# Performance work log

Hardware: AMD Instinct MI355X
Metric: run time of the kernel (lower is better)

The kernel has to match this reference:

```python
"""One inference step of a 4-layer hybrid autoregressive decoder trunk (post-norm DeepNorm).

Layer i uses token mixer (i mod 3): 0 = multi-scale causal pooling mixer, 1 = gated DeltaNet
(short causal conv on q/k/v, per-head decay, chunked delta rule), 2 = retention (RetNet,
multi-scale per-head decay, chunkwise recurrent). Every layer is followed by a dense SwiGLU FFN.
Each sublayer: x <- LayerNorm(alpha * x + sublayer(x)), alpha = (2*DEPTH)**0.25.

Inputs:
  x_prompt       (BATCH, SEQ, D_MODEL)            new sequences, positions 0..SEQ-1
  x_sample       (DEC_BATCH, DEC_SEQ, D_MODEL)    new tokens at positions PAST_LEN..
  state_pool     (N_POOL_LAYERS, DEC_BATCH, POOL_BUF, D_MODEL)        last 15 pooling-mixer input rows
  state_gdn_conv (N_GDN_LAYERS, DEC_BATCH, GDN_CONV-1, GDN_CONV_CH)   last 3 pre-conv q/k/v rows
  state_gdn      (N_GDN_LAYERS, DEC_BATCH, GDN_HEADS, GDN_DK, GDN_DV) delta-rule state
  state_ret      (N_RET_LAYERS, DEC_BATCH, RET_HEADS, RET_DK, RET_DV) retention state
  followed by the weights.
Output tuple:
  (y_prompt (BATCH, SEQ, D_MODEL), y_sample (DEC_BATCH, DEC_SEQ, D_MODEL),
   new_pool_prompt (N_POOL_LAYERS, BATCH, POOL_BUF, D_MODEL), new_pool_sample (N_POOL_LAYERS, DEC_BATCH, POOL_BUF, D_MODEL),
   new_gdn_conv_prompt (N_GDN_LAYERS, BATCH, 3, GDN_CONV_CH), new_gdn_conv_sample (N_GDN_LAYERS, DEC_BATCH, 3, GDN_CONV_CH),
   new_gdn_prompt (N_GDN_LAYERS, BATCH, H, DK, DV), new_gdn_sample (N_GDN_LAYERS, DEC_BATCH, H, DK, DV),
   new_ret_prompt (N_RET_LAYERS, BATCH, H, DK, DV_R), new_ret_sample (N_RET_LAYERS, DEC_BATCH, H, DK, DV_R))
"""
import math
import jax, jax.numpy as jnp
from jax import lax

D_MODEL = 1024
BATCH = 8
SEQ = 2048
DEPTH = 4
DEC_BATCH = 128
DEC_SEQ = 1
PAST_LEN = 16384

N_MIXERS = 3
N_POOL_LAYERS = (DEPTH + 2) // 3
N_GDN_LAYERS = (DEPTH + 1) // 3
N_RET_LAYERS = DEPTH // 3

POOL_WINDOWS = (2, 4, 8, 16)
N_POOL_GROUPS = len(POOL_WINDOWS)
POOL_GROUP = D_MODEL // N_POOL_GROUPS
POOL_BUF = max(POOL_WINDOWS) - 1

GDN_HEADS = 8
GDN_DK = D_MODEL // GDN_HEADS
GDN_DV = D_MODEL // GDN_HEADS
GDN_CONV = 4
GDN_CONV_CH = GDN_HEADS * (2 * GDN_DK + GDN_DV)
GDN_IN = GDN_CONV_CH + GDN_HEADS * GDN_DV + 2 * GDN_HEADS

RET_HEADS = 8
RET_DK = D_MODEL // RET_HEADS
RET_DV = 2 * RET_DK
RET_IN = 2 * RET_HEADS * RET_DK + 2 * RET_HEADS * RET_DV
ROPE_BASE = 10000.0

D_FF = -(-8 * D_MODEL // (3 * 256)) * 256
CHUNK = 64
DN_ALPHA = (2 * DEPTH) ** 0.25
DN_BETA = (8 * DEPTH) ** -0.25
LN_EPS = 1e-5
RMS_EPS = 1e-6


F32 = jnp.float32


def chunk_len(T):
    return CHUNK if T % CHUNK == 0 else T


def layer_norm(x, g, b):
    x32 = x.astype(F32)
    mu = jnp.mean(x32, -1, keepdims=True)
    var = jnp.mean(jnp.square(x32 - mu), -1, keepdims=True)
    return ((x32 - mu) * lax.rsqrt(var + LN_EPS) * g.astype(F32) + b.astype(F32)).astype(x.dtype)


def swiglu(x, w13, w2):
    a, b = jnp.split(x @ w13, 2, axis=-1)
    return (jax.nn.silu(a) * b) @ w2


def l2norm(x):
    return x * lax.rsqrt(jnp.sum(x * x, -1, keepdims=True) + RMS_EPS)


def rope(x, pos):
    half = x.shape[-1] // 2
    freqs = ROPE_BASE ** (-jnp.arange(half, dtype=F32) / half)
    ang = pos[:, None] * freqs[None, :]
    cos = jnp.cos(ang)[None, :, None, :]
    sin = jnp.sin(ang)[None, :, None, :]
    x1, x2 = x[..., :half], x[..., half:]
    return jnp.concatenate([x1 * cos - x2 * sin, x1 * sin + x2 * cos], axis=-1)


def pool_mixer(x, buf, n_valid, w, scale):
    T = x.shape[1]
    P = POOL_BUF
    ext = jnp.concatenate([buf.astype(x.dtype), x], axis=1)
    c = jnp.pad(jnp.cumsum(ext.astype(F32), axis=1), ((0, 0), (1, 0), (0, 0)))
    t = jnp.arange(T)
    means = []
    for gi, win in enumerate(POOL_WINDOWS):
        lo, hi = gi * POOL_GROUP, (gi + 1) * POOL_GROUP
        s = c[:, P + 1:P + 1 + T, lo:hi] - c[:, P + 1 - win:P + 1 - win + T, lo:hi]
        cnt = jnp.minimum(t + 1 + n_valid, win).astype(F32)
        means.append(s / cnt[None, :, None])
    pooled = jnp.concatenate(means, axis=-1) - x.astype(F32)
    B = x.shape[0]
    pg = pooled.reshape(B, T, N_POOL_GROUPS, POOL_GROUP)
    out = jnp.einsum('btgc,gcd->btgd', pg, w.astype(F32)).reshape(B, T, D_MODEL)
    return (out * scale.astype(F32)).astype(x.dtype), ext[:, -P:]


def causal_conv(u, buf, w):
    T = u.shape[1]
    ext = jnp.concatenate([buf.astype(u.dtype), u], axis=1)
    y = ext[:, 0:T] * w[0]
    for j in range(1, GDN_CONV):
        y = y + ext[:, j:j + T] * w[j]
    return jax.nn.silu(y), ext[:, -(GDN_CONV - 1):]


def gated_delta_rule(q, k, v, g, beta, S0):
    B, T, H, dk = q.shape
    dv = v.shape[-1]
    C = chunk_len(T)
    N = T // C

    def blocks(a):
        a = jnp.moveaxis(a, 2, 1)
        return a.reshape((B, H, N, C) + a.shape[3:])

    q, k, v, g, beta = blocks(q), blocks(k), blocks(v), blocks(g), blocks(beta)
    gc = jnp.cumsum(g, axis=-1)
    lower = jnp.tril(jnp.ones((C, C), bool))
    strict = jnp.tril(jnp.ones((C, C), bool), -1)
    diff = gc[..., :, None] - gc[..., None, :]
    decay = jnp.where(lower, jnp.exp(jnp.where(lower, diff, 0.0)), 0.0)
    kb = k * beta[..., None]
    Lm = jnp.where(strict, jnp.einsum('bhnid,bhnjd->bhnij', kb, k) * decay, 0.0)
    eye = jnp.eye(C, dtype=F32)
    Tinv = lax.linalg.triangular_solve(eye + Lm, jnp.broadcast_to(eye, Lm.shape),
                                       left_side=True, lower=True, unit_diagonal=True)
    u = jnp.einsum('bhnij,bhnje->bhnie', Tinv, v * beta[..., None])
    wk = jnp.einsum('bhnij,bhnjd->bhnid', Tinv, kb * jnp.exp(gc)[..., None])
    attn = jnp.einsum('bhnid,bhnjd->bhnij', q, k) * decay
    qg = q * jnp.exp(gc)[..., None]
    kg = k * jnp.exp(gc[..., -1:] - gc)[..., None]
    glast = jnp.exp(gc[..., -1])
    xs = tuple(jnp.moveaxis(a, 2, 0) for a in (u, wk, attn, qg, kg, glast))

    def step(S, xn):
        u_n, w_n, a_n, qg_n, kg_n, gl_n = xn
        v_new = u_n - jnp.einsum('bhcd,bhde->bhce', w_n, S)
        o_n = jnp.einsum('bhcd,bhde->bhce', qg_n, S) + jnp.einsum('bhij,bhje->bhie', a_n, v_new)
        S = S * gl_n[..., None, None] + jnp.einsum('bhcd,bhce->bhde', kg_n, v_new)
        return S, o_n

    S, o = lax.scan(step, S0, xs)
    o = jnp.moveaxis(o, 0, 2).reshape(B, H, T, dv)
    return jnp.moveaxis(o, 1, 2), S


def gdn_mixer(x, conv_buf, S0, w_in, conv_w, a_log, dt_bias, norm_g, w_out):
    B, T, _ = x.shape
    H, dk, dv = GDN_HEADS, GDN_DK, GDN_DV
    proj = x @ w_in
    qkv, new_buf = causal_conv(proj[..., :GDN_CONV_CH], conv_buf, conv_w)
    o1 = GDN_CONV_CH + H * dv
    z = proj[..., GDN_CONV_CH:o1].astype(F32)
    b_logit = proj[..., o1:o1 + H].astype(F32)
    a_in = proj[..., o1 + H:].astype(F32)
    qkv = qkv.astype(F32)
    q = l2norm(qkv[..., :H * dk].reshape(B, T, H, dk)) * dk ** -0.5
    k = l2norm(qkv[..., H * dk:2 * H * dk].reshape(B, T, H, dk))
    v = qkv[..., 2 * H * dk:].reshape(B, T, H, dv)
    beta = jax.nn.sigmoid(b_logit)
    g = -jnp.exp(a_log.astype(F32)) * jax.nn.softplus(a_in + dt_bias.astype(F32))
    o, S = gated_delta_rule(q, k, v, g, beta, S0.astype(F32))
    o = o * lax.rsqrt(jnp.mean(o * o, -1, keepdims=True) + RMS_EPS) * norm_g.astype(F32)
    o = (o.reshape(B, T, H * dv) * jax.nn.silu(z)).astype(x.dtype)
    return o @ w_out, new_buf, S.astype(S0.dtype)


def retention(q, k, v, S0):
    B, T, H, dk = q.shape
    dv = v.shape[-1]
    C = chunk_len(T)
    N = T // C
    lg = jnp.log(1.0 - 2.0 ** (-5.0 - jnp.arange(H, dtype=F32)))
    idx = jnp.arange(C, dtype=F32)
    diff = idx[:, None] - idx[None, :]
    decay = jnp.where(diff >= 0, jnp.exp(jnp.maximum(diff, 0.0)[None] * lg[:, None, None]), 0.0)
    xi = jnp.exp((idx + 1.0)[None, :] * lg[:, None])
    zeta = jnp.exp((C - 1.0 - idx)[None, :] * lg[:, None])
    gC = jnp.exp(C * lg)

    def blocks(a):
        a = jnp.moveaxis(a, 2, 1)
        return a.reshape((B, H, N, C) + a.shape[3:])

    q, k, v = blocks(q), blocks(k), blocks(v)
    attn = jnp.einsum('bhnid,bhnjd->bhnij', q, k) * decay[:, None]
    inner = jnp.einsum('bhnij,bhnje->bhnie', attn, v)
    qx = q * xi[:, None, :, None]
    kz = k * zeta[:, None, :, None]
    xs = tuple(jnp.moveaxis(a, 2, 0) for a in (inner, qx, kz, v))

    def step(S, xn):
        in_n, qx_n, kz_n, v_n = xn
        o_n = in_n + jnp.einsum('bhcd,bhde->bhce', qx_n, S)
        S = gC[:, None, None] * S + jnp.einsum('bhcd,bhce->bhde', kz_n, v_n)
        return S, o_n

    S, o = lax.scan(step, S0, xs)
    o = jnp.moveaxis(o, 0, 2).reshape(B, H, T, dv)
    return jnp.moveaxis(o, 1, 2), S


def retention_mixer(x, S0, pos0, w_in, w_out):
    B, T, _ = x.shape
    H, dk, dv = RET_HEADS, RET_DK, RET_DV
    proj = (x @ w_in).astype(F32)
    q = proj[..., :H * dk].reshape(B, T, H, dk)
    k = proj[..., H * dk:2 * H * dk].reshape(B, T, H, dk)
    v = proj[..., 2 * H * dk:2 * H * dk + H * dv].reshape(B, T, H, dv)
    gate = proj[..., 2 * H * dk + H * dv:]
    pos = pos0 + jnp.arange(T, dtype=F32)
    q = rope(q, pos)
    k = rope(k, pos) * dk ** -0.5
    o, S = retention(q, k, v, S0.astype(F32))
    mu = jnp.mean(o, -1, keepdims=True)
    var = jnp.mean(jnp.square(o - mu), -1, keepdims=True)
    o = (o - mu) * lax.rsqrt(var + LN_EPS)
    o = (jax.nn.silu(gate) * o.reshape(B, T, H * dv)).astype(x.dtype)
    return o @ w_out, S.astype(S0.dtype)


def trunk(x, pool_buf, pool_valid, conv_buf, gdn_S, ret_S, pos0,
          pool_w, pool_scale, gdn_w_in, gdn_conv_w, gdn_a_log, gdn_dt_bias, gdn_norm_g, gdn_w_out,
          ret_w_in, ret_w_out, ffn_w13, ffn_w2, ln_g, ln_b):
    new_pool, new_conv, new_gdn, new_ret = [], [], [], []
    for i in range(DEPTH):
        kind, j = i % N_MIXERS, i // N_MIXERS
        if kind == 0:
            mix, nb = pool_mixer(x, pool_buf[j], pool_valid, pool_w[j], pool_scale[j])
            new_pool.append(nb)
        elif kind == 1:
            mix, nc, ns = gdn_mixer(x, conv_buf[j], gdn_S[j], gdn_w_in[j], gdn_conv_w[j], gdn_a_log[j],
                                    gdn_dt_bias[j], gdn_norm_g[j], gdn_w_out[j])
            new_conv.append(nc)
            new_gdn.append(ns)
        else:
            mix, ns = retention_mixer(x, ret_S[j], pos0, ret_w_in[j], ret_w_out[j])
            new_ret.append(ns)
        x = layer_norm(DN_ALPHA * x + mix, ln_g[i, 0], ln_b[i, 0])
        x = layer_norm(DN_ALPHA * x + swiglu(x, ffn_w13[i], ffn_w2[i]), ln_g[i, 1], ln_b[i, 1])
    return x, jnp.stack(new_pool), jnp.stack(new_conv), jnp.stack(new_gdn), jnp.stack(new_ret)


def setup_inputs(seed: int = 0) -> dict:
    key = jax.random.key(seed)
    ks = jax.random.split(key, 20)

    def nrm(k, shape, s):
        return jax.random.normal(k, shape, F32) * s

    x_prompt = nrm(ks[0], (BATCH, SEQ, D_MODEL), 1.0)
    x_sample = nrm(ks[1], (DEC_BATCH, DEC_SEQ, D_MODEL), 1.0)
    state_pool = nrm(ks[2], (N_POOL_LAYERS, DEC_BATCH, POOL_BUF, D_MODEL), 1.0)
    state_gdn_conv = nrm(ks[3], (N_GDN_LAYERS, DEC_BATCH, GDN_CONV - 1, GDN_CONV_CH), 1.0)
    state_gdn = nrm(ks[4], (N_GDN_LAYERS, DEC_BATCH, GDN_HEADS, GDN_DK, GDN_DV), GDN_DK ** -0.5)
    state_ret = nrm(ks[5], (N_RET_LAYERS, DEC_BATCH, RET_HEADS, RET_DK, RET_DV), 0.1)
    pool_w = nrm(ks[6], (N_POOL_LAYERS, N_POOL_GROUPS, POOL_GROUP, POOL_GROUP), POOL_GROUP ** -0.5 * DN_BETA)
    pool_scale = 1.0 + nrm(ks[7], (N_POOL_LAYERS, D_MODEL), 0.05)
    gdn_w_in = nrm(ks[8], (N_GDN_LAYERS, D_MODEL, GDN_IN), D_MODEL ** -0.5)
    gdn_conv_w = nrm(ks[9], (N_GDN_LAYERS, GDN_CONV, GDN_CONV_CH), GDN_CONV ** -0.5)
    gdn_a_log = jnp.log(jax.random.uniform(ks[10], (N_GDN_LAYERS, GDN_HEADS), F32, 1.0, 16.0))
    dt = jnp.exp(jax.random.uniform(ks[11], (N_GDN_LAYERS, GDN_HEADS), F32, math.log(1e-3), math.log(1e-1)))
    gdn_dt_bias = dt + jnp.log(-jnp.expm1(-dt))
    gdn_norm_g = 1.0 + nrm(ks[12], (N_GDN_LAYERS, GDN_DV), 0.05)
    gdn_w_out = nrm(ks[13], (N_GDN_LAYERS, GDN_HEADS * GDN_DV, D_MODEL), (GDN_HEADS * GDN_DV) ** -0.5 * DN_BETA)
    ret_w_in = nrm(ks[14], (N_RET_LAYERS, D_MODEL, RET_IN), D_MODEL ** -0.5)
    ret_w_out = nrm(ks[15], (N_RET_LAYERS, RET_HEADS * RET_DV, D_MODEL), (RET_HEADS * RET_DV) ** -0.5 * DN_BETA)
    ffn_w13 = nrm(ks[16], (DEPTH, D_MODEL, 2 * D_FF), D_MODEL ** -0.5)
    ffn_w2 = nrm(ks[17], (DEPTH, D_FF, D_MODEL), D_FF ** -0.5 * DN_BETA)
    ln_g = 1.0 + nrm(ks[18], (DEPTH, 2, D_MODEL), 0.05)
    ln_b = nrm(ks[19], (DEPTH, 2, D_MODEL), 0.02)
    return {'x_prompt': x_prompt, 'x_sample': x_sample,
            'state_pool': state_pool, 'state_gdn_conv': state_gdn_conv,
            'state_gdn': state_gdn, 'state_ret': state_ret,
            'pool_w': pool_w, 'pool_scale': pool_scale,
            'gdn_w_in': gdn_w_in, 'gdn_conv_w': gdn_conv_w, 'gdn_a_log': gdn_a_log,
            'gdn_dt_bias': gdn_dt_bias, 'gdn_norm_g': gdn_norm_g, 'gdn_w_out': gdn_w_out,
            'ret_w_in': ret_w_in, 'ret_w_out': ret_w_out,
            'ffn_w13': ffn_w13, 'ffn_w2': ffn_w2, 'ln_g': ln_g, 'ln_b': ln_b}


def reference(x_prompt, x_sample, state_pool, state_gdn_conv, state_gdn, state_ret,
              pool_w, pool_scale, gdn_w_in, gdn_conv_w, gdn_a_log, gdn_dt_bias, gdn_norm_g, gdn_w_out,
              ret_w_in, ret_w_out, ffn_w13, ffn_w2, ln_g, ln_b):
    pool0 = jnp.zeros((N_POOL_LAYERS, BATCH, POOL_BUF, D_MODEL), x_prompt.dtype)
    conv0 = jnp.zeros((N_GDN_LAYERS, BATCH, GDN_CONV - 1, GDN_CONV_CH), x_prompt.dtype)
    gdn0 = jnp.zeros((N_GDN_LAYERS, BATCH, GDN_HEADS, GDN_DK, GDN_DV), state_gdn.dtype)
    ret0 = jnp.zeros((N_RET_LAYERS, BATCH, RET_HEADS, RET_DK, RET_DV), state_ret.dtype)
    y_prompt, pool_p, conv_p, gdn_p, ret_p = trunk(
        x_prompt, pool0, 0, conv0, gdn0, ret0, 0,
        pool_w, pool_scale, gdn_w_in, gdn_conv_w, gdn_a_log, gdn_dt_bias, gdn_norm_g, gdn_w_out,
        ret_w_in, ret_w_out, ffn_w13, ffn_w2, ln_g, ln_b)
    y_sample, pool_s, conv_s, gdn_s, ret_s = trunk(
        x_sample, state_pool, min(PAST_LEN, POOL_BUF), state_gdn_conv, state_gdn, state_ret, PAST_LEN,
        pool_w, pool_scale, gdn_w_in, gdn_conv_w, gdn_a_log, gdn_dt_bias, gdn_norm_g, gdn_w_out,
        ret_w_in, ret_w_out, ffn_w13, ffn_w2, ln_g, ln_b)
    return (y_prompt, y_sample, pool_p, pool_s, conv_p, conv_s, gdn_p, gdn_s, ret_p, ret_s)
```

## Files before the change

kernel.hip:

```cpp
#include <hip/hip_runtime.h>
#include <hip/hip_cooperative_groups.h>
#include <cstdio>
namespace cg = cooperative_groups;

#ifndef N_LAUNCHES
#define N_LAUNCHES 1
#endif

#ifndef PH_MASK
#define PH_MASK 0x7ffff
#endif
#define EN(x) (((PH_MASK) >> (x)) & 1)
#define LAS __attribute__((address_space(3)))
typedef unsigned short bf16_t;
typedef short bf16x8 __attribute__((ext_vector_type(8)));
typedef float f32x4 __attribute__((ext_vector_type(4)));
typedef float f32x2 __attribute__((ext_vector_type(2)));
typedef unsigned u32x4 __attribute__((ext_vector_type(4)));
typedef unsigned u32x2 __attribute__((ext_vector_type(2)));

constexpr int D = 1024, NB = 8, T = 2048, MPR = NB * T, NS = 128, MR = MPR + NS, MP = 16640;
constexpr int DFF = 2816, GIN = 4112, GINP = 4352, RIN = 6144, PBUF = 15, CCH = 3072;
constexpr float DN_ALPHA = 1.6817928305074290f;
constexpr float LN_EPS = 1e-5f, RMS_EPS = 1e-6f;
constexpr int NPH = 20;
constexpr int LDS_BYTES = 147456;

constexpr size_t O_YP = 0;
constexpr size_t O_YS = O_YP + (size_t)MPR * D;
constexpr size_t O_PP = O_YS + (size_t)NS * D;
constexpr size_t O_PS = O_PP + (size_t)2 * NB * PBUF * D;
constexpr size_t O_CP = O_PS + (size_t)2 * NS * PBUF * D;
constexpr size_t O_CS = O_CP + (size_t)NB * 3 * CCH;
constexpr size_t O_GP = O_CS + (size_t)NS * 3 * CCH;
constexpr size_t O_GS = O_GP + (size_t)NB * 8 * 128 * 128;
constexpr size_t O_RP = O_GS + (size_t)NS * 8 * 128 * 128;
constexpr size_t O_RS = O_RP + (size_t)NB * 8 * 128 * 256;
constexpr size_t O_END = O_RS + (size_t)NS * 8 * 128 * 256;

constexpr size_t al256(size_t x) { return (x + 255) & ~(size_t)255; }
constexpr size_t WS_STATS = 0;
constexpr size_t NCFOLD = 4 * 5632 + GINP + RIN;
constexpr size_t WS_C1 = al256(WS_STATS + (size_t)8 * MP * 32 * 4);
constexpr size_t WS_C2 = al256(WS_C1 + NCFOLD * 4);
constexpr size_t WS_ZERO_END = al256(WS_C2 + NCFOLD * 4);
constexpr size_t WS_WPOOL = WS_ZERO_END;
constexpr size_t WS_W13 = al256(WS_WPOOL + (size_t)2 * 4 * 256 * 256 * 2);
constexpr size_t WS_W2 = al256(WS_W13 + (size_t)4 * 5632 * 1024 * 2);
constexpr size_t WS_WGI = al256(WS_W2 + (size_t)4 * 1024 * 2816 * 2);
constexpr size_t WS_WGO = al256(WS_WGI + (size_t)GINP * 1024 * 2);
constexpr size_t WS_WRI = al256(WS_WGO + (size_t)1024 * 1024 * 2);
constexpr size_t WS_WRO = al256(WS_WRI + (size_t)RIN * 1024 * 2);
constexpr size_t WS_ROPE = al256(WS_WRO + (size_t)1024 * 2048 * 2);
constexpr size_t WS_YA = al256(WS_ROPE + (size_t)2049 * 64 * 2 * 4);
constexpr size_t WS_YB = al256(WS_YA + (size_t)MP * D * 2);
constexpr size_t WS_O = al256(WS_YB + (size_t)MP * D * 2);
constexpr size_t WS_PROJS = al256(WS_O + (size_t)MP * 2048 * 2);
constexpr size_t WS_BIG = al256(WS_PROJS + (size_t)MP * 16 * 4);
constexpr size_t WS_GAT = al256(WS_BIG + (size_t)MP * RIN * 2);
constexpr size_t WS_GGL = al256(WS_GAT + (size_t)2048 * 64 * 64 * 2);
constexpr size_t WS_END = al256(WS_GGL + (size_t)2048 * 4);
constexpr size_t WS_GWK = WS_YA;
constexpr size_t WS_GQG = WS_O + (size_t)MP * D * 2;
constexpr size_t WS_GKG = WS_BIG + (size_t)MP * 4096 * 2;
constexpr size_t WS_GU = WS_GKG + (size_t)2048 * 64 * 128 * 2;
static_assert((size_t)2048 * 64 * 128 * 2 <= (size_t)MP * D * 2, "gdn scratch");
static_assert(WS_GU + (size_t)2048 * 64 * 128 * 2 <= WS_BIG + (size_t)MP * RIN * 2, "gdn scratch");

struct Params { const float* in[20]; float* out; unsigned char* ws; int ph_lo, ph_hi; };
constexpr int PTAB_OFF = 144 * 1024 - 256;
struct Ctx {
    const unsigned __attribute__((address_space(3)))* tab;
    __device__ __forceinline__ unsigned long long raw(int i) const {
        const unsigned lo = __builtin_amdgcn_readfirstlane(tab[2 * i]), hi = __builtin_amdgcn_readfirstlane(tab[2 * i + 1]);
        return ((unsigned long long)hi << 32) | lo; }
    __device__ __forceinline__ const float* in(int i) const { return (const float*)raw(i); }
    __device__ __forceinline__ float* out() const { return (float*)raw(20); }
    __device__ __forceinline__ unsigned char* ws() const { return (unsigned char*)raw(21); }
};

__device__ __forceinline__ unsigned cvt_pk_bf16(float lo, float hi) { unsigned r; asm("v_cvt_pk_bf16_f32 %0, %1, %2" : "=v"(r) : "v"(lo), "v"(hi)); return r; }
__device__ __forceinline__ float bf_lo(unsigned w) { return __uint_as_float(w << 16); }
__device__ __forceinline__ float bf_hi(unsigned w) { return __uint_as_float(w & 0xffff0000u); }
__device__ __forceinline__ float bf2f(bf16_t b) { return __uint_as_float(((unsigned)b) << 16); }
__device__ __forceinline__ bf16_t f2bf(float f) { return (bf16_t)(cvt_pk_bf16(f, 0.f) & 0xffffu); }
__device__ __forceinline__ float fsigmoid(float x) { return __builtin_amdgcn_rcpf(1.0f + __expf(-x)); }
__device__ __forceinline__ float fsilu(float x) { return x * fsigmoid(x); }
__device__ __forceinline__ int opaque_tid() { int t = threadIdx.x; asm volatile("" : "+v"(t)); return t; }
__device__ __forceinline__ float wave_sum(float v) {
#pragma unroll
    for (int o = 32; o >= 1; o >>= 1) v += __shfl_xor(v, o);
    return v;
}
__device__ __forceinline__ void ln_finish(float s, float q, float& mu, float& rstd) {
    mu = s * (1.0f / 1024.0f);
    const float var = fmaxf(q * (1.0f / 1024.0f) - mu * mu, 0.f);
    rstd = rsqrtf(var + LN_EPS);
}
__device__ __forceinline__ void ln_stats(const float* st, int r, float& mu, float& rstd) {
    const f32x4* sp = (const f32x4*)(st + 32 * (size_t)r);
    float s = 0.f, q = 0.f;
#pragma unroll
    for (int i = 0; i < 8; ++i) { const f32x4 v = sp[i]; s += v.x; q += v.y; s += v.z; q += v.w; }
    ln_finish(s, q, mu, rstd);
}
__device__ __forceinline__ void ln_stats4(const float* st, int r, int fq, float& mu, float& rstd) {
    const f32x4* sp = (const f32x4*)(st + 32 * (size_t)r) + 2 * fq;
    const f32x4 v0 = sp[0], v1 = sp[1];
    float s = (v0.x + v0.z) + (v1.x + v1.z), q = (v0.y + v0.w) + (v1.y + v1.w);
    s += __shfl_xor(s, 16); q += __shfl_xor(q, 16); s += __shfl_xor(s, 32); q += __shfl_xor(q, 32);
    ln_finish(s, q, mu, rstd);
}

namespace pg8 {
constexpr int BM = 256, BK = 64, HALF = 128, HTB = HALF * BK * 2, STAGE_BYTES = 8 * HTB, NXCD = 8, WGM = 8;
__device__ __forceinline__ int lds_byte(int r, int c) { const int st = (r >> 4) * 2 + (c >> 5), rr = r & 15, cc = c & 31, ob = rr * 64 + cc * 2; return st * 1024 + (ob ^ (((ob >> 9) & 1) << 5)); }
__device__ __forceinline__ void stage_rc(int b, int& R, int& C) { const int st = b / 1024, sb = b % 1024, swz = sb ^ (((sb >> 9) & 1) << 5); R = (st >> 1) * 16 + swz / 64; C = (st & 1) * 32 + (swz % 64) / 2; }
__device__ __forceinline__ int perm32(int rho) { const int n = rho >> 4, i = rho & 15; return 8 * (i >> 2) + 4 * n + (i & 3); }

struct Unit { int pm, pn; };
struct Gemm { const bf16_t* A; const bf16_t* Bt; int lda, K, nM, nN, apn; };

struct StaticOrder {
    int nM, nN, nwg, G, c;
    __device__ void init(int nM_, int nN_, int G_, int c_) { nM = nM_; nN = nN_; nwg = nM * nN; G = G_; c = c_; }
    __device__ bool next(int i, Unit& u) const {
        const long L = (long)i * G + c; if (L >= nwg) return false;
        int wgid = (int)L; { const int q = nwg / NXCD, r = nwg % NXCD, xcd = wgid % NXCD, off = wgid / NXCD; wgid = (xcd < r ? xcd * (q + 1) : r * (q + 1) + (xcd - r) * q) + off; }
        const int nig = WGM * nN, gid = wgid / nig, fm = gid * WGM, gsz = (nM - fm) < WGM ? (nM - fm) : WGM;
        u.pm = fm + ((wgid % nig) % gsz); u.pn = (wgid % nig) / gsz; return true;
    }
};

template <class Epi>
__device__ __forceinline__ void gemm_phase(LAS unsigned char* lds, const Gemm g, const StaticOrder& S, const Epi& E) {
    int tid_ = threadIdx.x; asm volatile("" : "+v"(tid_));
    const int tid = tid_, wid = __builtin_amdgcn_readfirstlane(tid >> 6), lane = tid & 63, wr = wid >> 2, wc = wid & 3, fr = lane & 15, fq = lane >> 4;
    const int K = g.K, nt = K / BK;
    unsigned voffA[2], voffB[2];
#pragma unroll
    for (int i = 0; i < 2; ++i) { int R, C; stage_rc(tid * 16 + i * 8192, R, C); const int Rb = (R & ~31) + perm32(R & 31);
        voffA[i] = (unsigned)(R * g.lda + C) * 2u; voffB[i] = (unsigned)(Rb * K + C) * 2u; }
    const size_t kstep = (size_t)(BK * 2);
    const size_t hstepA = (size_t)HALF * g.lda * 2, hstepB = (size_t)HALF * K * 2;
    const size_t tstepA = 2 * hstepA, tstepB = 2 * hstepB;
    const unsigned ldsw = (unsigned)wid * 1024u;
    const int aoff = lds_byte(wr * 64 + fr, fq * 8), boff = lds_byte(wc * 32 + fr, fq * 8);
#define PG8_SA(b, h) (((b) * 2 + (h)) * HTB)
#define PG8_SB(b, h) ((4 + (b) * 2 + (h)) * HTB)
#define PG8_STAGE(bufoff, gbase, voff) do { _Pragma("unroll") for (int _i = 0; _i < 2; ++_i) \
        __builtin_amdgcn_global_load_lds((const unsigned*)((const char*)(gbase) + (voff)[_i]), (LAS unsigned*)(lds + (bufoff) + ldsw + _i * 8192), 16, 0, 0); } while (0)
#define PG8_LDA(dst, b, h) do { _Pragma("unroll") for (int m = 0; m < 4; ++m) _Pragma("unroll") for (int k = 0; k < 2; ++k) dst[m][k] = *(const LAS bf16x8*)(lds + PG8_SA(b, h) + aoff + m * 2048 + k * 1024); } while (0)
#define PG8_LDB(dst, b, h) do { _Pragma("unroll") for (int n = 0; n < 2; ++n) _Pragma("unroll") for (int k = 0; k < 2; ++k) dst[n][k] = *(const LAS bf16x8*)(lds + PG8_SB(b, h) + boff + n * 2048 + k * 1024); } while (0)
#define PG8_MMA(ai, bj, At, Bt) do { __builtin_amdgcn_s_setprio(1); _Pragma("unroll") for (int m = 0; m < 4; ++m) _Pragma("unroll") for (int n = 0; n < 2; ++n) _Pragma("unroll") for (int k = 0; k < 2; ++k) \
        acc[ai][bj][m][n] = __builtin_amdgcn_mfma_f32_16x16x32_bf16(Bt[n][k], At[m][k], acc[ai][bj][m][n], 0, 0, 0); __builtin_amdgcn_s_setprio(0); } while (0)
#define PG8_WAIT_V(n) asm volatile("s_waitcnt vmcnt(" #n ")" ::: "memory")
#define PG8_WAIT_L(n) asm volatile("s_waitcnt lgkmcnt(" #n ")" ::: "memory")
#define PG8_BAR __builtin_amdgcn_s_barrier()
#define PG8_SCHED __builtin_amdgcn_sched_barrier(0)
    Unit cur, nxt; int ui = 0;
    if (!S.next(0, cur)) return;
    f32x4 acc[2][2][4][2];
#pragma unroll
    for (int a = 0; a < 2; ++a)
#pragma unroll
        for (int b = 0; b < 2; ++b)
#pragma unroll
            for (int m = 0; m < 4; ++m)
#pragma unroll
                for (int n = 0; n < 2; ++n) acc[a][b][m][n] = (f32x4){0.f, 0.f, 0.f, 0.f};
    bf16x8 At[4][2], B0[2][2], B1[2][2];
    const char* cA = (const char*)g.A + (size_t)cur.pm * tstepA + (size_t)cur.pn * g.apn; const char* cB = (const char*)g.Bt + (size_t)cur.pn * tstepB;
    PG8_STAGE(PG8_SB(0, 0), cB, voffB); PG8_STAGE(PG8_SA(0, 0), cA, voffA); PG8_STAGE(PG8_SB(0, 1), cB + hstepB, voffB); PG8_STAGE(PG8_SA(0, 1), cA + hstepA, voffA);
    if (wr == 1) PG8_BAR;
    PG8_WAIT_V(4); PG8_BAR;
    PG8_STAGE(PG8_SB(1, 0), cB + kstep, voffB); PG8_STAGE(PG8_SA(1, 0), cA + kstep, voffA); PG8_STAGE(PG8_SB(1, 1), cB + hstepB + kstep, voffB);
    PG8_WAIT_V(6); PG8_BAR;
    for (;;) {
        const bool has_next = S.next(ui + 1, nxt);
        const char* nA = has_next ? (const char*)g.A + (size_t)nxt.pm * tstepA + (size_t)nxt.pn * g.apn : cA; const char* nB = has_next ? (const char*)g.Bt + (size_t)nxt.pn * tstepB : cB;
        for (int t = 0; t < nt; t += 2) {
            const bool last = (t == nt - 2);
            const char* a1 = cA + (size_t)(t + 1) * kstep;
            const char* a2 = last ? nA : cA + (size_t)(t + 2) * kstep; const char* b2 = last ? nB : cB + (size_t)(t + 2) * kstep;
            const char* a3 = a2 + kstep; const char* b3 = b2 + kstep;
            PG8_LDB(B0, 0, 0); PG8_SCHED; PG8_LDA(At, 0, 0); PG8_STAGE(PG8_SA(1, 1), a1 + hstepA, voffA);
            PG8_WAIT_L(8); PG8_BAR; PG8_WAIT_L(0); PG8_MMA(0, 0, At, B0); PG8_BAR; PG8_SCHED;
            PG8_LDB(B1, 0, 1); PG8_STAGE(PG8_SB(0, 0), b2, voffB);
            PG8_BAR; PG8_WAIT_L(0); PG8_MMA(0, 1, At, B1); PG8_BAR;
            PG8_LDA(At, 0, 1); PG8_STAGE(PG8_SA(0, 0), a2, voffA);
            PG8_BAR; PG8_WAIT_L(0); PG8_MMA(1, 0, At, B0); PG8_BAR; PG8_SCHED;
            PG8_STAGE(PG8_SB(0, 1), b2 + hstepB, voffB);
            PG8_WAIT_V(6); PG8_BAR; PG8_MMA(1, 1, At, B1); PG8_BAR;
            PG8_LDB(B0, 1, 0); PG8_SCHED; PG8_LDA(At, 1, 0); PG8_STAGE(PG8_SA(0, 1), a2 + hstepA, voffA);
            PG8_WAIT_L(8); PG8_BAR; PG8_WAIT_L(0); PG8_MMA(0, 0, At, B0); PG8_BAR; PG8_SCHED;
            PG8_LDB(B1, 1, 1); PG8_STAGE(PG8_SB(1, 0), b3, voffB);
            PG8_BAR; PG8_WAIT_L(0); PG8_MMA(0, 1, At, B1); PG8_BAR;
            PG8_LDA(At, 1, 1); PG8_STAGE(PG8_SA(1, 0), a3, voffA);
            PG8_BAR; PG8_WAIT_L(0); PG8_MMA(1, 0, At, B0); PG8_BAR; PG8_SCHED;
            PG8_STAGE(PG8_SB(1, 1), b3 + hstepB, voffB);
            PG8_WAIT_V(6); PG8_BAR; PG8_MMA(1, 1, At, B1); PG8_BAR;
        }
        E(acc, cur, wr, wc, fr, fq);
        if (!has_next) break;
#pragma unroll
        for (int a = 0; a < 2; ++a)
#pragma unroll
            for (int b = 0; b < 2; ++b)
#pragma unroll
                for (int m = 0; m < 4; ++m)
#pragma unroll
                    for (int n = 0; n < 2; ++n) acc[a][b][m][n] = (f32x4){0.f, 0.f, 0.f, 0.f};
        cur = nxt; cA = nA; cB = nB; ++ui;
    }
    PG8_WAIT_V(0);
    if (wr == 0) PG8_BAR;
    PG8_BAR;
#undef PG8_SA
#undef PG8_SB
#undef PG8_STAGE
#undef PG8_LDA
#undef PG8_LDB
#undef PG8_MMA
#undef PG8_WAIT_V
#undef PG8_WAIT_L
#undef PG8_BAR
#undef PG8_SCHED
}
}

enum { E_RES_IN = 0, E_RES_LN = 1, E_SWIGLU = 2, E_GDN = 3, E_RET = 4 };
template <int MODE> struct Epi {
    const float* st_in; const float* c1; const float* c2;
    const float* xp; const float* xs;
    const bf16_t* yprev; const float* lg; const float* lb;
    const float* cscale;
    float* st_out; bf16_t* yout;
    bf16_t* ob; float* of; const float* rope;
    __device__ __forceinline__ void operator()(const f32x4 (&acc)[2][2][4][2], const pg8::Unit& u, int wr, int wc, int fr, int fq) const {
        const int rowb = u.pm * 256 + wr * 64 + fr;
        const int colb = u.pn * 256 + wc * 32 + 8 * fq;
#pragma unroll
        for (int ai = 0; ai < 2; ++ai)
#pragma unroll
            for (int m = 0; m < 4; ++m) {
                const int r = rowb + ai * 128 + m * 16;
                float mu = 0.f, rstd = 1.f;
                if constexpr (MODE != E_RES_IN) ln_stats4(st_in, r, fq, mu, rstd);
                if constexpr (MODE < 2) {
                    float s = 0.f, q = 0.f;
#pragma unroll
                    for (int bj = 0; bj < 2; ++bj) {
                        const int c0 = colb + bj * 128;
                        f32x4 x0, x1;
                        if constexpr (MODE == E_RES_IN) {
                            const float* src = (u.pm < MPR / 256 ? xp + (size_t)r * D : xs + (size_t)(r - MPR < NS ? r - MPR : NS - 1) * D);
                            x0 = *(const f32x4*)(src + c0); x1 = *(const f32x4*)(src + c0 + 4);
                        } else {
                            const u32x4 w = *(const u32x4*)(yprev + (size_t)r * D + c0);
                            x0 = (f32x4){bf_lo(w.x), bf_hi(w.x), bf_lo(w.y), bf_hi(w.y)}; x1 = (f32x4){bf_lo(w.z), bf_hi(w.z), bf_lo(w.w), bf_hi(w.w)};
                            x0 = (x0 - mu) * rstd * *(const f32x4*)(lg + c0) + *(const f32x4*)(lb + c0); x1 = (x1 - mu) * rstd * *(const f32x4*)(lg + c0 + 4) + *(const f32x4*)(lb + c0 + 4);
                        }
                        f32x4 a0 = acc[ai][bj][m][0], a1 = acc[ai][bj][m][1];
                        if (cscale) { a0 *= *(const f32x4*)(cscale + c0); a1 *= *(const f32x4*)(cscale + c0 + 4); }
                        const f32x4 y0 = x0 * DN_ALPHA + a0, y1 = x1 * DN_ALPHA + a1;
                        u32x4 o; o.x = cvt_pk_bf16(y0[0], y0[1]); o.y = cvt_pk_bf16(y0[2], y0[3]); o.z = cvt_pk_bf16(y1[0], y1[1]); o.w = cvt_pk_bf16(y1[2], y1[3]);
                        *(u32x4*)(yout + (size_t)r * D + c0) = o;
                        s += (y0[0] + y0[1]) + (y0[2] + y0[3]) + (y1[0] + y1[1]) + (y1[2] + y1[3]);
                        q += (y0[0] * y0[0] + y0[1] * y0[1]) + (y0[2] * y0[2] + y0[3] * y0[3]) + (y1[0] * y1[0] + y1[1] * y1[1]) + (y1[2] * y1[2] + y1[3] * y1[3]);
                    }
                    s += __shfl_xor(s, 16); s += __shfl_xor(s, 32); q += __shfl_xor(q, 16); q += __shfl_xor(q, 32);
                    if (fq == 0) *(f32x2*)(st_out + 32 * (size_t)r + 2 * (u.pn * 4 + wc)) = (f32x2){s, q};
                } else {
#pragma unroll
                    for (int bj = 0; bj < 2; ++bj) {
                        const int c0 = colb + bj * 128;
                        const f32x4 h0 = (acc[ai][bj][m][0] - *(const f32x4*)(c1 + c0) * mu) * rstd + *(const f32x4*)(c2 + c0), h1 = (acc[ai][bj][m][1] - *(const f32x4*)(c1 + c0 + 4) * mu) * rstd + *(const f32x4*)(c2 + c0 + 4);
                        if constexpr (MODE == E_SWIGLU) {
                            u32x2 o; o.x = cvt_pk_bf16(fsilu(h0[0]) * h0[1], fsilu(h0[2]) * h0[3]); o.y = cvt_pk_bf16(fsilu(h1[0]) * h1[1], fsilu(h1[2]) * h1[3]);
                            *(u32x2*)(ob + (size_t)r * DFF + (c0 >> 1)) = o;
                        } else if constexpr (MODE == E_GDN) {
                            if (c0 < 4096) {
                                u32x4 o; o.x = cvt_pk_bf16(h0[0], h0[1]); o.y = cvt_pk_bf16(h0[2], h0[3]); o.z = cvt_pk_bf16(h1[0], h1[1]); o.w = cvt_pk_bf16(h1[2], h1[3]);
                                *(u32x4*)(ob + (size_t)r * 4096 + c0) = o;
                            } else if (c0 < GIN) {
                                *(f32x4*)(of + (size_t)r * 16 + (c0 - 4096)) = h0; *(f32x4*)(of + (size_t)r * 16 + (c0 - 4096) + 4) = h1;
                            }
                        } else {
                            if (u.pn < 8) {
                                const int pidx = r < MPR ? (r & (T - 1)) : T;
                                const int hb = c0 & ~127, i0 = (c0 & 127) >> 1;
                                const f32x4 t0 = *(const f32x4*)(rope + ((size_t)pidx * 64 + i0) * 2), t1 = *(const f32x4*)(rope + ((size_t)pidx * 64 + i0) * 2 + 4);
                                const float sc = c0 >= 1024 ? 0.088388347648318f : 1.0f;
                                const float a0 = (h0[0] * t0[0] - h0[1] * t0[1]) * sc, a1 = (h0[2] * t0[2] - h0[3] * t0[3]) * sc, a2 = (h1[0] * t1[0] - h1[1] * t1[1]) * sc, a3 = (h1[2] * t1[2] - h1[3] * t1[3]) * sc;
                                const float e0 = (h0[0] * t0[1] + h0[1] * t0[0]) * sc, e1 = (h0[2] * t0[3] + h0[3] * t0[2]) * sc, e2 = (h1[0] * t1[1] + h1[1] * t1[0]) * sc, e3 = (h1[2] * t1[3] + h1[3] * t1[2]) * sc;
                                u32x2 o1, o2; o1.x = cvt_pk_bf16(a0, a1); o1.y = cvt_pk_bf16(a2, a3); o2.x = cvt_pk_bf16(e0, e1); o2.y = cvt_pk_bf16(e2, e3);
                                *(u32x2*)(ob + (size_t)r * RIN + hb + i0) = o1; *(u32x2*)(ob + (size_t)r * RIN + hb + 64 + i0) = o2;
                            } else {
                                u32x4 o; o.x = cvt_pk_bf16(h0[0], h0[1]); o.y = cvt_pk_bf16(h0[2], h0[3]); o.z = cvt_pk_bf16(h1[0], h1[1]); o.w = cvt_pk_bf16(h1[2], h1[3]);
                                *(u32x4*)(ob + (size_t)r * RIN + c0) = o;
                            }
                        }
                    }
                }
                asm volatile("" ::: "memory");
            }
    }
};

template <int MAP  >
__device__ __forceinline__ int map_col(int j) {
    if (MAP == 1) return 2 * (j % DFF) + (j / DFF);
    if (MAP == 2) { if (j < 2048) { const int hb = j & ~127, d = j & 127; return hb + 2 * (d & 63) + (d >> 6); } }
    return j;
}
template <int MAP>
__device__ __forceinline__ void transpose_tile(int tid, LAS float* tile, const float* __restrict__ src, int Nsrc, int K, int k0, int j0, bf16_t* __restrict__ dst,
                                               const float* __restrict__ g, const float* __restrict__ b, float& s1, float& s2) {
#pragma unroll
    for (int p = 0; p < 2; ++p) {
        const int idx = tid + p * 512, kk = idx >> 4, j4 = (idx & 15) * 4;
        f32x4 v = (f32x4){0.f, 0.f, 0.f, 0.f};
        if (j0 + j4 < Nsrc) v = *(const f32x4*)(src + (size_t)(k0 + kk) * Nsrc + j0 + j4);
        tile[kk * 65 + j4 + 0] = v[0]; tile[kk * 65 + j4 + 1] = v[1]; tile[kk * 65 + j4 + 2] = v[2]; tile[kk * 65 + j4 + 3] = v[3];
    }
    __syncthreads();
    const int jj = tid >> 3, kc = tid & 7, j = j0 + jj;
    const int n = map_col<MAP>(j);
    unsigned w[4];
#pragma unroll
    for (int e = 0; e < 4; ++e) {
        const int ka = kc * 8 + 2 * e;
        const float v0 = tile[ka * 65 + jj], v1 = tile[(ka + 1) * 65 + jj];
        float g0 = 1.f, g1 = 1.f;
        if (g) { g0 = g[k0 + ka]; g1 = g[k0 + ka + 1]; }
        w[e] = cvt_pk_bf16(v0 * g0, v1 * g1);
        if (g) { s1 += bf_lo(w[e]) + bf_hi(w[e]); s2 += b[k0 + ka] * v0 + b[k0 + ka + 1] * v1; }
    }
    if (j < Nsrc) { u32x4 o; o.x = w[0]; o.y = w[1]; o.z = w[2]; o.w = w[3]; *(u32x4*)(dst + (size_t)n * K + k0 + kc * 8) = o; }
    __syncthreads();
}
template <int MAP>
__device__ __forceinline__ void fold_strip(int tid, LAS float* tile, const float* __restrict__ src, int Nsrc, int j0, bf16_t* __restrict__ dst,
                                           const float* __restrict__ g, const float* __restrict__ b, float* c1, float* c2) {
    float s1 = 0.f, s2 = 0.f;
    for (int kt = 0; kt < 16; ++kt) transpose_tile<MAP>(tid, tile, src, Nsrc, 1024, kt * 64, j0, dst, g, b, s1, s2);
    s1 += __shfl_xor(s1, 1); s1 += __shfl_xor(s1, 2); s1 += __shfl_xor(s1, 4);
    s2 += __shfl_xor(s2, 1); s2 += __shfl_xor(s2, 2); s2 += __shfl_xor(s2, 4);
    const int j = j0 + (tid >> 3);
    if ((tid & 7) == 0 && j < Nsrc) { const int n = map_col<MAP>(j); c1[n] = s1; c2[n] = s2; }
}

template <int LAYER>
__device__ __forceinline__ f32x2 pool_x(const float* xin, const bf16_t* y, const float* st, const f32x2 g2, const f32x2 b2, int r, int c) {
    if constexpr (LAYER == 0) { return *(const f32x2*)(xin + (size_t)r * D + c); }
    else { float mu, rstd; ln_stats(st, r, mu, rstd); const unsigned w = *(const unsigned*)(y + (size_t)r * D + c); f32x2 v; v.x = (bf_lo(w) - mu) * rstd * g2.x + b2.x; v.y = (bf_hi(w) - mu) * rstd * g2.y + b2.y; return v; }
}
template <int LAYER>
__device__ void pool_stencil_phase(const Ctx& p, int li  , const bf16_t* y, const float* st, const float* lg, const float* lb, bf16_t* apool) {
    const int tid = opaque_tid(), c = tid * 2;
    const int win = 2 << (c >> 8);
    f32x2 g2 = (f32x2){1.f, 1.f}, b2 = (f32x2){0.f, 0.f};
    if constexpr (LAYER != 0) { g2 = *(const f32x2*)(lg + c); b2 = *(const f32x2*)(lb + c); }
    const float* xp = p.in(0);
    float* out = p.out();
    for (int item = blockIdx.x; item < NB * 64; item += gridDim.x) {
        const int b = item >> 6, t0 = (item & 63) * 32, rb = b * T;
        f32x2 s = (f32x2){0.f, 0.f};
        for (int j = 1; j < win; ++j) if (t0 - j >= 0) { const f32x2 v = pool_x<LAYER>(xp, y, st, g2, b2, rb + t0 - j, c); s += v; }
        for (int t = t0; t < t0 + 32; ++t) {
            const f32x2 xv = pool_x<LAYER>(xp, y, st, g2, b2, rb + t, c);
            s += xv;
            const float inv = 1.0f / (float)(t + 1 < win ? t + 1 : win);
            const f32x2 pv = s * inv - xv;
            *(unsigned*)(apool + (size_t)(rb + t) * D + c) = cvt_pk_bf16(pv.x, pv.y);
            if (t >= T - PBUF) *(f32x2*)(out + O_PP + ((size_t)(li * NB + b) * PBUF + (t - (T - PBUF))) * D + c) = xv;
            if (t - win + 1 >= 0) { const f32x2 v = pool_x<LAYER>(xp, y, st, g2, b2, rb + t - win + 1, c); s -= v; }
        }
    }
    const float* spool = p.in(2) + (size_t)li * NS * PBUF * D;
    for (int i = blockIdx.x; i < NS; i += gridDim.x) {
        f32x2 xv;
        if constexpr (LAYER == 0) xv = *(const f32x2*)(p.in(1) + (size_t)i * D + c); else xv = pool_x<LAYER>(nullptr, y, st, g2, b2, MPR + i, c);
        f32x2 s = xv;
        for (int j = 1; j < win; ++j) s += *(const f32x2*)(spool + ((size_t)i * PBUF + (PBUF - j)) * D + c);
        const f32x2 pv = s * (1.0f / (float)win) - xv;
        *(unsigned*)(apool + (size_t)(MPR + i) * D + c) = cvt_pk_bf16(pv.x, pv.y);
        float* dst = out + O_PS + ((size_t)(li * NS + i) * PBUF) * D + c;
        for (int q = 0; q < PBUF - 1; ++q) *(f32x2*)(dst + (size_t)q * D) = *(const f32x2*)(spool + ((size_t)i * PBUF + q + 1) * D + c);
        *(f32x2*)(dst + (size_t)(PBUF - 1) * D) = xv;
    }
}

__device__ void prep_phase(const Ctx& p, LAS unsigned char* lds) {
    LAS float* tile = (LAS float*)lds;
    unsigned char* ws = p.ws();
    const int G = gridDim.x, bid = blockIdx.x, tid = opaque_tid();
    float* c1 = (float*)(ws + WS_C1); float* c2 = (float*)(ws + WS_C2);
    const float* ln_g = p.in(18); const float* ln_b = p.in(19);
    float d1 = 0.f, d2 = 0.f;
    for (int t = bid; t < 4 * 88 + 65 + 96; t += G) {
        if (t < 352) { const int mi = t / 88, jt = t % 88;
            fold_strip<1>(tid, tile, p.in(16) + (size_t)mi * 1024 * 5632, 5632, jt * 64, (bf16_t*)(ws + WS_W13) + (size_t)mi * 5632 * 1024, ln_g + (size_t)(mi * 2) * D, ln_b + (size_t)(mi * 2) * D, c1 + mi * 5632, c2 + mi * 5632); }
        else if (t < 352 + 65) { fold_strip<0>(tid, tile, p.in(8), GIN, (t - 352) * 64, (bf16_t*)(ws + WS_WGI), ln_g + 1 * D, ln_b + 1 * D, c1 + 4 * 5632, c2 + 4 * 5632); }
        else { fold_strip<2>(tid, tile, p.in(14), RIN, (t - 417) * 64, (bf16_t*)(ws + WS_WRI), ln_g + 3 * D, ln_b + 3 * D, c1 + 4 * 5632 + GINP, c2 + 4 * 5632 + GINP); }
    }
    for (int t = bid; t < 8 * 16; t += G) { const int mi = t >> 4, tt = t & 15;
        transpose_tile<0>(tid, tile, p.in(6) + (size_t)mi * 65536, 256, 256, (tt >> 2) * 64, (tt & 3) * 64, (bf16_t*)(ws + WS_WPOOL) + (size_t)mi * 65536, nullptr, nullptr, d1, d2); }
    for (int t = bid; t < 4 * 44 * 16; t += G) { const int mi = t / 704, tt = t % 704, kt = tt / 16, jt = tt % 16;
        transpose_tile<0>(tid, tile, p.in(17) + (size_t)mi * 2816 * 1024, 1024, 2816, kt * 64, jt * 64, (bf16_t*)(ws + WS_W2) + (size_t)mi * 1024 * 2816, nullptr, nullptr, d1, d2); }
    for (int t = bid; t < 16 * 16; t += G) { const int kt = t / 16, jt = t % 16;
        transpose_tile<0>(tid, tile, p.in(13), 1024, 1024, kt * 64, jt * 64, (bf16_t*)(ws + WS_WGO), nullptr, nullptr, d1, d2); }
    for (int t = bid; t < 32 * 16; t += G) { const int kt = t / 16, jt = t % 16;
        transpose_tile<0>(tid, tile, p.in(15), 1024, 2048, kt * 64, jt * 64, (bf16_t*)(ws + WS_WRO), nullptr, nullptr, d1, d2); }
    for (size_t i = (size_t)bid * 512 + tid; i < (size_t)(GINP - GIN) * 1024 / 8; i += (size_t)G * 512) ((u32x4*)((bf16_t*)(ws + WS_WGI) + (size_t)GIN * 1024))[i] = (u32x4){0u, 0u, 0u, 0u};
    float* rope = (float*)(ws + WS_ROPE);
    for (int e = bid * 512 + tid; e < 2049 * 64; e += G * 512) {
        const int i = e & 63, pi = e >> 6; const double pos = pi < T ? (double)pi : 16384.0;
        const double freq = exp(-(double)i * (9.210340371976184 / 64.0));
        const double rev = pos * freq * 0.15915494309189535; const float fr = (float)(rev - floor(rev));
        rope[2 * e] = __builtin_amdgcn_cosf(fr); rope[2 * e + 1] = __builtin_amdgcn_sinf(fr);
    }
    pool_stencil_phase<0>(p, 0, nullptr, nullptr, nullptr, nullptr, (bf16_t*)(ws + WS_O));
}

typedef short s16x4 __attribute__((ext_vector_type(4)));
typedef __bf16 bf16v2 __attribute__((ext_vector_type(2)));
__device__ __forceinline__ unsigned pkbf(float lo, float hi) { bf16v2 v = {(__bf16)lo, (__bf16)hi}; return __builtin_bit_cast(unsigned, v); }
#define MFMA16(a, b, c) __builtin_amdgcn_mfma_f32_16x16x32_bf16((a), (b), (c), 0, 0, 0)
__device__ __forceinline__ bf16x8 tr_frag(LAS const unsigned char* img, int pitch, int k0, int c0, int lane) {
    const int i16 = lane & 15;
    LAS const unsigned char* a = img + (k0 + 8 * (lane >> 4) + (i16 >> 2)) * pitch + (c0 + 4 * (i16 & 3)) * 2;
    const s16x4 lo = __builtin_amdgcn_ds_read_tr16_b64_v4i16((LAS s16x4*)a);
    const s16x4 hi = __builtin_amdgcn_ds_read_tr16_b64_v4i16((LAS s16x4*)(a + 4 * pitch));
    return __builtin_shufflevector(lo, hi, 0, 1, 2, 3, 4, 5, 6, 7);
}
__device__ __forceinline__ bf16x8 row_frag(LAS const unsigned char* img, int pitch, int r0, int k0, int lane) {
    return *(LAS const bf16x8*)(img + (r0 + (lane & 15)) * pitch + (k0 + 8 * (lane >> 4)) * 2);
}
__device__ __forceinline__ bf16x8 row_frag_perm(LAS const unsigned char* img, int pitch, int r0, int k0, int lane) {
    LAS const unsigned char* a = img + (r0 + (lane & 15)) * pitch + (k0 + 4 * (lane >> 4)) * 2;
    const s16x4 lo = *(LAS const s16x4*)a, hi = *(LAS const s16x4*)(a + 32);
    return __builtin_shufflevector(lo, hi, 0, 1, 2, 3, 4, 5, 6, 7);
}
__device__ __forceinline__ bf16x8 pack_acc_pair(const f32x4& x, const f32x4& y) {
    u32x4 w; w.x = pkbf(x[0], x[1]); w.y = pkbf(x[2], x[3]); w.z = pkbf(y[0], y[1]); w.w = pkbf(y[2], y[3]);
    return __builtin_bit_cast(bf16x8, w);
}


__device__ void gdn_phase_a(const Ctx& p, LAS unsigned char* lds) {
    constexpr int PQ = 272, PX = 144, LP = 68;
    unsigned char* ws = p.ws();
    const bf16_t* PROJ = (const bf16_t*)(ws + WS_BIG); const float* PROJS = (const float*)(ws + WS_PROJS);
    bf16_t* GWK = (bf16_t*)(ws + WS_GWK); bf16_t* GQG = (bf16_t*)(ws + WS_GQG); bf16_t* GKG = (bf16_t*)(ws + WS_GKG); bf16_t* GU = (bf16_t*)(ws + WS_GU);
    bf16_t* GAT = (bf16_t*)(ws + WS_GAT); float* GGL = (float*)(ws + WS_GGL);
    LAS unsigned char* Kr = lds; LAS unsigned char* Qr = Kr + 64 * PQ; LAS unsigned char* VB = Qr + 64 * PQ; LAS unsigned char* KE = VB + 64 * PQ;
    LAS float* Lf = (LAS float*)(KE + 64 * PQ); LAS unsigned char* Xr = (LAS unsigned char*)(Lf + 64 * LP);
    LAS float* cw = (LAS float*)(Xr + 64 * PX); LAS float* gcs = cw + 4 * 384; LAS float* bet = gcs + 64;
    const int tid = opaque_tid(), lane = tid & 63, wid = __builtin_amdgcn_readfirstlane(tid >> 6), kg = lane >> 4, l15 = lane & 15;
    const int lrow = tid >> 3, lseg = tid & 7;
    const float* convw = p.in(9);
    for (int grp = blockIdx.x; grp < 256; grp += gridDim.x) {
        const int bh = grp >> 2, b = bh >> 3, h = bh & 7;
        __syncthreads();
        for (int i = tid; i < 4 * 384; i += 512) { const int j = i / 384, ch = i - j * 384; cw[i] = convw[j * CCH + (ch >> 7) * 1024 + h * 128 + (ch & 127)]; }
        const float Aneg = -__expf(p.in(10)[h]), dtb = p.in(11)[h];
        for (int e = 0; e < 8; ++e) {
            const int n = (grp & 3) * 8 + e, item = bh * 32 + n, row0 = b * T + n * 64, tseq = n * 64 + lrow;
            float xv[3][16];
            __syncthreads();
#pragma unroll
            for (int part = 0; part < 3; ++part)
#pragma unroll
                for (int gs = 0; gs < 2; ++gs) {
                    const int ch0 = lseg * 16 + gs * 8, gcol = part * 1024 + h * 128 + ch0;
                    float a[8];
#pragma unroll
                    for (int q = 0; q < 8; ++q) a[q] = 0.f;
#pragma unroll
                    for (int j = 0; j < 4; ++j) {
                        if (tseq - 3 + j >= 0) {
                            const u32x4 x = *(const u32x4*)(PROJ + (size_t)(row0 + lrow - 3 + j) * 4096 + gcol);
                            const f32x4 w0 = *(LAS const f32x4*)(cw + j * 384 + part * 128 + ch0), w1 = *(LAS const f32x4*)(cw + j * 384 + part * 128 + ch0 + 4);
                            a[0] += w0[0] * bf_lo(x.x); a[1] += w0[1] * bf_hi(x.x); a[2] += w0[2] * bf_lo(x.y); a[3] += w0[3] * bf_hi(x.y);
                            a[4] += w1[0] * bf_lo(x.z); a[5] += w1[1] * bf_hi(x.z); a[6] += w1[2] * bf_lo(x.w); a[7] += w1[3] * bf_hi(x.w);
                        }
                    }
#pragma unroll
                    for (int q = 0; q < 8; ++q) xv[part][gs * 8 + q] = fsilu(a[q]);
                }
            float sq = 0.f, sk = 0.f;
#pragma unroll
            for (int q = 0; q < 16; ++q) { sq += xv[0][q] * xv[0][q]; sk += xv[1][q] * xv[1][q]; }
            sq += __shfl_xor(sq, 1); sq += __shfl_xor(sq, 2); sq += __shfl_xor(sq, 4); sk += __shfl_xor(sk, 1); sk += __shfl_xor(sk, 2); sk += __shfl_xor(sk, 4);
            const float qn = rsqrtf(sq + RMS_EPS) * 0.088388347648318f, kn = rsqrtf(sk + RMS_EPS);
            if (wid == 0) {
                const size_t r2 = (size_t)(row0 + lane);
                const float x = PROJS[r2 * 16 + 8 + h] + dtb; const float sp = x > 20.f ? x : log1pf(__expf(x));
                float g = Aneg * sp;
#pragma unroll
                for (int o = 1; o < 64; o <<= 1) { const float t = __shfl_up(g, o); if (lane >= o) g += t; }
                gcs[lane] = g; bet[lane] = fsigmoid(PROJS[r2 * 16 + h]);
            }
            __syncthreads();
            {
                const float gcr = gcs[lrow], gcl = gcs[63], br = bet[lrow];
                const float eg = __expf(gcr), egl = __expf(gcl - gcr);
                if (tid == 0) GGL[item] = __expf(gcl);
#pragma unroll
                for (int gs = 0; gs < 2; ++gs) {
                    u32x4 wq, wk_, wv, we, wqg, wkg;
                    unsigned* pq = (unsigned*)&wq; unsigned* pk = (unsigned*)&wk_; unsigned* pv = (unsigned*)&wv; unsigned* pe = (unsigned*)&we; unsigned* pqg = (unsigned*)&wqg; unsigned* pkg = (unsigned*)&wkg;
#pragma unroll
                    for (int q2 = 0; q2 < 4; ++q2) {
                        const float q0 = xv[0][gs * 8 + 2 * q2] * qn, q1 = xv[0][gs * 8 + 2 * q2 + 1] * qn, k0 = xv[1][gs * 8 + 2 * q2] * kn, k1 = xv[1][gs * 8 + 2 * q2 + 1] * kn;
                        const float v0 = xv[2][gs * 8 + 2 * q2], v1 = xv[2][gs * 8 + 2 * q2 + 1];
                        pq[q2] = pkbf(q0, q1); pk[q2] = pkbf(k0, k1); pv[q2] = pkbf(v0 * br, v1 * br); pe[q2] = pkbf(k0 * br * eg, k1 * br * eg);
                        pqg[q2] = pkbf(q0 * eg, q1 * eg); pkg[q2] = pkbf(k0 * egl, k1 * egl);
                    }
                    const int off = lrow * PQ + (lseg * 16 + gs * 8) * 2;
                    *(LAS u32x4*)(Qr + off) = wq; *(LAS u32x4*)(Kr + off) = wk_; *(LAS u32x4*)(VB + off) = wv; *(LAS u32x4*)(KE + off) = we;
                    const size_t go = ((size_t)item * 64 + lrow) * 128 + lseg * 16 + gs * 8;
                    *(u32x4*)(GQG + go) = wqg; *(u32x4*)(GKG + go) = wkg;
                }
            }
            __syncthreads();
            for (int u = wid; u < 16; u += 8) {
                const int it = u >> 2, jt = u & 3, i = it * 16 + l15, j0 = jt * 16 + 4 * kg;
                u32x2 ao = (u32x2){0u, 0u};
                if (jt <= it) {
                    f32x4 kk = (f32x4){0.f, 0.f, 0.f, 0.f}, qk = kk;
#pragma unroll
                    for (int ks = 0; ks < 4; ++ks) { const bf16x8 a = row_frag(Kr, PQ, jt * 16, ks * 32, lane);
                        kk = MFMA16(a, row_frag(Kr, PQ, it * 16, ks * 32, lane), kk); qk = MFMA16(a, row_frag(Qr, PQ, it * 16, ks * 32, lane), qk); }
                    const float gi = gcs[i], bi = bet[i];
                    float lv[4], av[4];
#pragma unroll
                    for (int r = 0; r < 4; ++r) { const int j = j0 + r; const float dec = i >= j ? __expf(gi - gcs[j]) : 0.f; lv[r] = i > j ? bi * kk[r] * dec : 0.f; av[r] = qk[r] * dec; }
                    *(LAS f32x4*)(Lf + i * LP + j0) = (f32x4){lv[0], lv[1], lv[2], lv[3]};
                    ao.x = pkbf(av[0], av[1]); ao.y = pkbf(av[2], av[3]);
                }
                *(u32x2*)(GAT + ((size_t)item * 64 + i) * 64 + j0) = ao;
            }
            __syncthreads();
            if (wid == 0) {
                float x[64];
                int ln = lane; asm volatile("" : "+v"(ln));
                LAS const float* Lb = Lf; asm volatile("" : "+v"(Lb));
                LAS unsigned char* Xb = Xr + ln * 2; asm volatile("" : "+v"(Xb));
#pragma unroll
                for (int i = 0; i < 64; ++i) x[i] = 0.f;
#pragma unroll
                for (int i = 0; i < 64; ++i) {
                    float a0 = ln == i ? 1.f : 0.f, a1 = 0.f;
#pragma unroll
                    for (int j4 = 0; j4 < (i + 3) / 4; ++j4) { const f32x4 l = *(LAS const f32x4*)(Lb + i * LP + 4 * j4);
                        a0 -= l[0] * x[4 * j4]; a1 -= l[1] * x[4 * j4 + 1]; a0 -= l[2] * x[4 * j4 + 2]; a1 -= l[3] * x[4 * j4 + 3]; }
                    x[i] = a0 + a1;
                    *(LAS bf16_t*)(Xb + i * PX) = (bf16_t)(pkbf(x[i], 0.f) & 0xffffu);
                }
            }
            __syncthreads();
            for (int t8 = 0; t8 < 8; ++t8) {
                const int tile = wid + 8 * t8, kind = tile >> 5, ct = (tile >> 2) & 7, it = tile & 3;
                f32x4 acc = (f32x4){0.f, 0.f, 0.f, 0.f};
#pragma unroll
                for (int ks = 0; ks < 2; ++ks) acc = MFMA16(tr_frag(kind ? KE : VB, PQ, ks * 32, ct * 16, lane), row_frag(Xr, PX, it * 16, ks * 32, lane), acc);
                u32x2 o; o.x = pkbf(acc[0], acc[1]); o.y = pkbf(acc[2], acc[3]);
                *(u32x2*)((kind ? GWK : GU) + ((size_t)item * 64 + it * 16 + l15) * 128 + ct * 16 + 4 * kg) = o;
            }
        }
    }
}

__device__ void gdn_phase_b(const Ctx& p, LAS unsigned char* lds) {
    constexpr int PQ = 272, PA = 144;
    unsigned char* ws = p.ws();
    const bf16_t* PROJ = (const bf16_t*)(ws + WS_BIG); const float* PROJS = (const float*)(ws + WS_PROJS); bf16_t* O = (bf16_t*)(ws + WS_O);
    const int tid = opaque_tid(), lane = tid & 63, wid = __builtin_amdgcn_readfirstlane(tid >> 6), kg = lane >> 4, l15 = lane & 15;
    const int G = gridDim.x, bid = blockIdx.x;
    const float* norm_g = p.in(12);
    const int n_prompt = (G > 64) ? 64 : 0;
    if (bid < n_prompt) {
        const bf16_t* GWK = (const bf16_t*)(ws + WS_GWK); const bf16_t* GQG = (const bf16_t*)(ws + WS_GQG); const bf16_t* GKG = (const bf16_t*)(ws + WS_GKG); const bf16_t* GU = (const bf16_t*)(ws + WS_GU);
        const bf16_t* GAT = (const bf16_t*)(ws + WS_GAT); const float* GGL = (const float*)(ws + WS_GGL);
        LAS unsigned char* Wk = lds; LAS unsigned char* Qg = Wk + 64 * PQ; LAS unsigned char* Kg = Qg + 64 * PQ; LAS unsigned char* Vn = Kg + 64 * PQ; LAS unsigned char* At = Vn + 64 * PQ;
        LAS float* part = (LAS float*)(At + 64 * PA);
        const int b = bid >> 3, h = bid & 7, lrow = tid >> 3, lseg = tid & 7;
        f32x4 S[8];
#pragma unroll
        for (int dt = 0; dt < 8; ++dt) S[dt] = (f32x4){0.f, 0.f, 0.f, 0.f};
        const f32x4 ng = *(const f32x4*)(norm_g + wid * 16 + 4 * kg);
        u32x4 rw[2], rqg[2], rkg[2], rat; u32x2 ru[4], rz[4]; float gl;
#define GDN_LOAD(n) do { const size_t it_ = (size_t)(bid * 32 + (n)); const size_t go_ = (it_ * 64 + lrow) * 128 + lseg * 16; \
            rw[0] = *(const u32x4*)(GWK + go_); rw[1] = *(const u32x4*)(GWK + go_ + 8); rqg[0] = *(const u32x4*)(GQG + go_); rqg[1] = *(const u32x4*)(GQG + go_ + 8); \
            rkg[0] = *(const u32x4*)(GKG + go_); rkg[1] = *(const u32x4*)(GKG + go_ + 8); rat = *(const u32x4*)(GAT + (it_ * 64 + lrow) * 64 + lseg * 8); gl = GGL[it_]; \
            _Pragma("unroll") for (int it2 = 0; it2 < 4; ++it2) { ru[it2] = *(const u32x2*)(GU + (it_ * 64 + it2 * 16 + l15) * 128 + wid * 16 + 4 * kg); \
                rz[it2] = *(const u32x2*)(PROJ + (size_t)(b * T + (n) * 64 + it2 * 16 + l15) * 4096 + 3072 + h * 128 + wid * 16 + 4 * kg); } } while (0)
        GDN_LOAD(0);
        for (int n = 0; n < T / 64; ++n) {
            __syncthreads();
#pragma unroll
            for (int e = 0; e < 2; ++e) { const int off = lrow * PQ + (lseg * 16 + e * 8) * 2; *(LAS u32x4*)(Wk + off) = rw[e]; *(LAS u32x4*)(Qg + off) = rqg[e]; *(LAS u32x4*)(Kg + off) = rkg[e]; }
            *(LAS u32x4*)(At + lrow * PA + lseg * 16) = rat;
            u32x2 cu[4], cz[4]; const float cgl = gl;
#pragma unroll
            for (int it = 0; it < 4; ++it) { cu[it] = ru[it]; cz[it] = rz[it]; }
            __syncthreads();
            if (n + 1 < T / 64) GDN_LOAD(n + 1);
            bf16x8 sp[4];
#pragma unroll
            for (int s4 = 0; s4 < 4; ++s4) sp[s4] = pack_acc_pair(S[2 * s4], S[2 * s4 + 1]);
#pragma unroll
            for (int it = 0; it < 4; ++it) {
                f32x4 pacc = (f32x4){0.f, 0.f, 0.f, 0.f};
#pragma unroll
                for (int s4 = 0; s4 < 4; ++s4) pacc = MFMA16(sp[s4], row_frag_perm(Wk, PQ, it * 16, s4 * 32, lane), pacc);
                const float v0 = bf_lo(cu[it].x) - pacc[0], v1 = bf_hi(cu[it].x) - pacc[1], v2 = bf_lo(cu[it].y) - pacc[2], v3 = bf_hi(cu[it].y) - pacc[3];
                u32x2 w; w.x = pkbf(v0, v1); w.y = pkbf(v2, v3);
                *(LAS u32x2*)(Vn + (it * 16 + l15) * PQ + (wid * 16 + 4 * kg) * 2) = w;
            }
            f32x4 oacc[4];
#pragma unroll
            for (int it = 0; it < 4; ++it) { oacc[it] = (f32x4){0.f, 0.f, 0.f, 0.f};
#pragma unroll
                for (int s4 = 0; s4 < 4; ++s4) oacc[it] = MFMA16(sp[s4], row_frag_perm(Qg, PQ, it * 16, s4 * 32, lane), oacc[it]); }
            bf16x8 vf[2];
#pragma unroll
            for (int ks = 0; ks < 2; ++ks) vf[ks] = tr_frag(Vn, PQ, ks * 32, wid * 16, lane);
#pragma unroll
            for (int it = 0; it < 4; ++it)
#pragma unroll
                for (int ks = 0; ks < 2; ++ks) if (ks == 0 || it >= 2) oacc[it] = MFMA16(vf[ks], row_frag(At, PA, it * 16, ks * 32, lane), oacc[it]);
#pragma unroll
            for (int dt = 0; dt < 8; ++dt) { S[dt] *= cgl;
#pragma unroll
                for (int ks = 0; ks < 2; ++ks) S[dt] = MFMA16(tr_frag(Kg, PQ, ks * 32, dt * 16, lane), vf[ks], S[dt]); }
#pragma unroll
            for (int it = 0; it < 4; ++it) {
                float sq = oacc[it][0] * oacc[it][0] + oacc[it][1] * oacc[it][1] + oacc[it][2] * oacc[it][2] + oacc[it][3] * oacc[it][3];
                sq += __shfl_xor(sq, 16); sq += __shfl_xor(sq, 32);
                if (kg == 0) part[(it * 16 + l15) * 8 + wid] = sq;
            }
            __syncthreads();
#pragma unroll
            for (int it = 0; it < 4; ++it) {
                const f32x4 p0 = *(LAS const f32x4*)(part + (it * 16 + l15) * 8), p1 = *(LAS const f32x4*)(part + (it * 16 + l15) * 8 + 4);
                const float rn = rsqrtf(((p0[0] + p0[1]) + (p0[2] + p0[3]) + (p1[0] + p1[1]) + (p1[2] + p1[3])) * (1.0f / 128.0f) + RMS_EPS);
                const f32x4 o = oacc[it] * rn * ng;
                u32x2 w; w.x = pkbf(o[0] * fsilu(bf_lo(cz[it].x)), o[1] * fsilu(bf_hi(cz[it].x))); w.y = pkbf(o[2] * fsilu(bf_lo(cz[it].y)), o[3] * fsilu(bf_hi(cz[it].y)));
                *(u32x2*)(O + (size_t)(b * T + n * 64 + it * 16 + l15) * D + h * 128 + wid * 16 + 4 * kg) = w;
            }
        }
#undef GDN_LOAD
        float* dst = p.out() + O_GP + (size_t)(b * 8 + h) * 128 * 128;
#pragma unroll
        for (int dt = 0; dt < 8; ++dt)
#pragma unroll
            for (int r = 0; r < 4; ++r) dst[(size_t)(dt * 16 + 4 * kg + r) * 128 + wid * 16 + l15] = S[dt][r];
    } else {
        LAS float* qs = (LAS float*)lds; LAS float* ks = qs + 128; LAS float* vs = ks + 128; LAS float* ob = vs + 128; LAS float* sc = ob + 128;
        const int col = wid * 16 + l15, d0 = kg * 32;
        const float* convw = p.in(9); const float* sconv = p.in(3);
        for (int it = bid - n_prompt; it < NS * 8; it += G - n_prompt) {
            const int h = it & 7, sq = it >> 3, r = MPR + sq;
            if (tid < 384) {
                const int part = tid >> 7, dd = tid & 127, gch = part * 1024 + h * 128 + dd;
                float a = convw[3 * CCH + gch] * bf2f(PROJ[(size_t)r * 4096 + gch]);
#pragma unroll
                for (int j = 0; j < 3; ++j) a += convw[j * CCH + gch] * sconv[((size_t)sq * 3 + j) * CCH + gch];
                (part == 0 ? qs : (part == 1 ? ks : vs))[dd] = fsilu(a);
            }
            if (tid == 0) { const float x = PROJS[(size_t)r * 16 + 8 + h] + p.in(11)[h]; const float sp = x > 20.f ? x : log1pf(__expf(x));
                sc[0] = fsigmoid(PROJS[(size_t)r * 16 + h]); sc[1] = __expf(-__expf(p.in(10)[h]) * sp); }
            const float* s0 = p.in(4) + ((size_t)(sq * 8 + h) * 128 + d0) * 128 + col;
            float S[32];
#pragma unroll
            for (int dd = 0; dd < 32; ++dd) S[dd] = s0[(size_t)dd * 128];
            __syncthreads();
            if (wid == 0) {
                float q0 = qs[lane], q1 = qs[64 + lane], k0 = ks[lane], k1 = ks[64 + lane];
                const float qn = rsqrtf(wave_sum(q0 * q0 + q1 * q1) + RMS_EPS) * 0.088388347648318f, kn = rsqrtf(wave_sum(k0 * k0 + k1 * k1) + RMS_EPS);
                q0 *= qn; q1 *= qn; k0 *= kn; k1 *= kn;
                qs[lane] = q0; qs[64 + lane] = q1; ks[lane] = k0; ks[64 + lane] = k1;
                const float dt = wave_sum(q0 * k0 + q1 * k1);
                if (lane == 0) sc[2] = dt;
            }
            __syncthreads();
            float rp = 0.f, pp = 0.f;
#pragma unroll
            for (int dd = 0; dd < 32; ++dd) { rp += ks[d0 + dd] * S[dd]; pp += qs[d0 + dd] * S[dd]; }
            rp += __shfl_xor(rp, 16); rp += __shfl_xor(rp, 32); pp += __shfl_xor(pp, 16); pp += __shfl_xor(pp, 32);
            const float beta = sc[0], a = sc[1], qk = sc[2];
            const float vnew = beta * (vs[col] - a * rp);
            float* dst = p.out() + O_GS + ((size_t)(sq * 8 + h) * 128 + d0) * 128 + col;
#pragma unroll
            for (int dd = 0; dd < 32; ++dd) dst[(size_t)dd * 128] = a * S[dd] + ks[d0 + dd] * vnew;
            if (kg == 0) ob[col] = a * pp + qk * vnew;
            __syncthreads();
            if (wid == 0) {
                const float o0 = ob[lane], o1 = ob[64 + lane];
                const float rn = rsqrtf(wave_sum(o0 * o0 + o1 * o1) * (1.0f / 128.0f) + RMS_EPS);
                const float z0 = bf2f(PROJ[(size_t)r * 4096 + 3072 + h * 128 + lane]), z1 = bf2f(PROJ[(size_t)r * 4096 + 3072 + h * 128 + 64 + lane]);
                O[(size_t)r * D + h * 128 + lane] = f2bf(o0 * rn * norm_g[lane] * fsilu(z0));
                O[(size_t)r * D + h * 128 + 64 + lane] = f2bf(o1 * rn * norm_g[64 + lane] * fsilu(z1));
            }
            __syncthreads();
        }
    }
    const float* sconv2 = p.in(3);
    for (int idx = bid * 512 + tid; idx < NB * 3 * CCH; idx += G * 512) { const int b2 = idx / (3 * CCH), j = (idx / CCH) % 3, ch = idx % CCH;
        p.out()[O_CP + idx] = bf2f(PROJ[(size_t)(b2 * T + T - 3 + j) * 4096 + ch]); }
    for (int idx = bid * 512 + tid; idx < NS * 3 * CCH; idx += G * 512) { const int i = idx / (3 * CCH), j = (idx / CCH) % 3, ch = idx % CCH;
        p.out()[O_CS + idx] = j < 2 ? sconv2[((size_t)i * 3 + j + 1) * CCH + ch] : bf2f(PROJ[(size_t)(MPR + i) * 4096 + ch]); }
}

__device__ void ret_scan_phase(const Ctx& p, LAS unsigned char* lds) {
    constexpr int PQ = 272, PV = 528, PA = 144;
    unsigned char* ws = p.ws();
    const bf16_t* PR = (const bf16_t*)(ws + WS_BIG); bf16_t* O2 = (bf16_t*)(ws + WS_O);
    const int tid = opaque_tid(), lane = tid & 63, wid = __builtin_amdgcn_readfirstlane(tid >> 6), kg = lane >> 4, l15 = lane & 15;
    const int G = gridDim.x, bid = blockIdx.x;
    const int n_prompt = (G > 64) ? 64 : 0;
    if (bid < n_prompt) {
        LAS unsigned char* Qs = lds; LAS unsigned char* Ks = Qs + 64 * PQ; LAS unsigned char* Kz = Ks + 64 * PQ; LAS unsigned char* Vs = Kz + 64 * PQ; LAS unsigned char* At = Vs + 64 * PV;
        LAS float* part = (LAS float*)(At + 64 * PA); LAS float* pw = part + 64 * 8 * 2;
        const int b = bid >> 3, h = bid & 7;
        const float lg2 = log2f(1.0f - exp2f(-5.0f - (float)h));
        if (tid <= 64) pw[tid] = exp2f((float)tid * lg2);
        for (int i = tid; i < 64 * PA / 4; i += 512) ((LAS unsigned*)At)[i] = 0u;
        f32x4 S[8][2];
#pragma unroll
        for (int dt = 0; dt < 8; ++dt) { S[dt][0] = (f32x4){0.f, 0.f, 0.f, 0.f}; S[dt][1] = S[dt][0]; }
        const int lrow = tid >> 3, lseg = tid & 7;
        u32x4 rq[2], rk[2], rv[4];
        const bf16_t* gsrc = PR + (size_t)(b * T + lrow) * RIN;
#define RET_LOAD(n) do { const bf16_t* g_ = gsrc + (size_t)(n) * 64 * RIN; \
            rq[0] = *(const u32x4*)(g_ + h * 128 + lseg * 16); rq[1] = *(const u32x4*)(g_ + h * 128 + lseg * 16 + 8); \
            rk[0] = *(const u32x4*)(g_ + 1024 + h * 128 + lseg * 16); rk[1] = *(const u32x4*)(g_ + 1024 + h * 128 + lseg * 16 + 8); \
            _Pragma("unroll") for (int e = 0; e < 4; ++e) rv[e] = *(const u32x4*)(g_ + 2048 + h * 256 + lseg * 32 + e * 8); } while (0)
        RET_LOAD(0);
        __syncthreads();
        const float gC = pw[64];
        for (int n = 0; n < T / 64; ++n) {
            {
                const float z = pw[63 - lrow];
#pragma unroll
                for (int e = 0; e < 2; ++e) {
                    *(LAS u32x4*)(Qs + lrow * PQ + (lseg * 16 + e * 8) * 2) = rq[e];
                    *(LAS u32x4*)(Ks + lrow * PQ + (lseg * 16 + e * 8) * 2) = rk[e];
                    u32x4 kz; kz.x = pkbf(bf_lo(rk[e].x) * z, bf_hi(rk[e].x) * z); kz.y = pkbf(bf_lo(rk[e].y) * z, bf_hi(rk[e].y) * z);
                    kz.z = pkbf(bf_lo(rk[e].z) * z, bf_hi(rk[e].z) * z); kz.w = pkbf(bf_lo(rk[e].w) * z, bf_hi(rk[e].w) * z);
                    *(LAS u32x4*)(Kz + lrow * PQ + (lseg * 16 + e * 8) * 2) = kz;
                }
#pragma unroll
                for (int e = 0; e < 4; ++e) *(LAS u32x4*)(Vs + lrow * PV + (lseg * 32 + e * 8) * 2) = rv[e];
            }
            __syncthreads();
            if (n + 1 < T / 64) RET_LOAD(n + 1);
            for (int u = wid; u < 10; u += 8) {
                const int it = u < 1 ? 0 : (u < 3 ? 1 : (u < 6 ? 2 : 3)), jt = u - (it * (it + 1)) / 2;
                f32x4 acc = (f32x4){0.f, 0.f, 0.f, 0.f};
#pragma unroll
                for (int ks = 0; ks < 4; ++ks) acc = MFMA16(row_frag(Ks, PQ, jt * 16, ks * 32, lane), row_frag(Qs, PQ, it * 16, ks * 32, lane), acc);
                const int i = it * 16 + l15, j0 = jt * 16 + 4 * kg;
                float v[4];
#pragma unroll
                for (int r = 0; r < 4; ++r) { const int dd = i - (j0 + r); v[r] = dd >= 0 ? acc[r] * pw[dd < 0 ? 0 : dd] : 0.f; }
                u32x2 o; o.x = pkbf(v[0], v[1]); o.y = pkbf(v[2], v[3]);
                *(LAS u32x2*)(At + i * PA + j0 * 2) = o;
            }
            __syncthreads();
            f32x4 acc[2][4];
#pragma unroll
            for (int ct = 0; ct < 2; ++ct)
#pragma unroll
                for (int it = 0; it < 4; ++it) acc[ct][it] = (f32x4){0.f, 0.f, 0.f, 0.f};
#pragma unroll
            for (int s4 = 0; s4 < 4; ++s4) {
                const bf16x8 a0 = pack_acc_pair(S[2 * s4][0], S[2 * s4 + 1][0]), a1 = pack_acc_pair(S[2 * s4][1], S[2 * s4 + 1][1]);
#pragma unroll
                for (int it = 0; it < 4; ++it) { const bf16x8 bq = row_frag_perm(Qs, PQ, it * 16, s4 * 32, lane);
                    acc[0][it] = MFMA16(a0, bq, acc[0][it]); acc[1][it] = MFMA16(a1, bq, acc[1][it]); }
            }
#pragma unroll
            for (int it = 0; it < 4; ++it) { const float xi = pw[it * 16 + l15 + 1]; acc[0][it] *= xi; acc[1][it] *= xi; }
            bf16x8 vf[2][2];
#pragma unroll
            for (int ct = 0; ct < 2; ++ct)
#pragma unroll
                for (int ks = 0; ks < 2; ++ks) vf[ct][ks] = tr_frag(Vs, PV, ks * 32, wid * 32 + ct * 16, lane);
#pragma unroll
            for (int it = 0; it < 4; ++it)
#pragma unroll
                for (int ks = 0; ks < 2; ++ks) if (ks == 0 || it >= 2) { const bf16x8 ba = row_frag(At, PA, it * 16, ks * 32, lane);
                    acc[0][it] = MFMA16(vf[0][ks], ba, acc[0][it]); acc[1][it] = MFMA16(vf[1][ks], ba, acc[1][it]); }
#pragma unroll
            for (int dt = 0; dt < 8; ++dt) { S[dt][0] *= gC; S[dt][1] *= gC;
#pragma unroll
                for (int ks = 0; ks < 2; ++ks) { const bf16x8 ak = tr_frag(Kz, PQ, ks * 32, dt * 16, lane);
                    S[dt][0] = MFMA16(ak, vf[0][ks], S[dt][0]); S[dt][1] = MFMA16(ak, vf[1][ks], S[dt][1]); } }
            u32x2 gt[2][4];
#pragma unroll
            for (int it = 0; it < 4; ++it) { const size_t r = (size_t)(b * T + n * 64 + it * 16 + l15);
#pragma unroll
                for (int ct = 0; ct < 2; ++ct) gt[ct][it] = *(const u32x2*)(PR + r * RIN + 4096 + h * 256 + wid * 32 + ct * 16 + 4 * kg); }
#pragma unroll
            for (int it = 0; it < 4; ++it) {
                float sm = 0.f, sq = 0.f;
#pragma unroll
                for (int ct = 0; ct < 2; ++ct)
#pragma unroll
                    for (int r = 0; r < 4; ++r) { const float x = acc[ct][it][r]; sm += x; sq += x * x; }
                sm += __shfl_xor(sm, 16); sm += __shfl_xor(sm, 32); sq += __shfl_xor(sq, 16); sq += __shfl_xor(sq, 32);
                if (kg == 0) *(LAS f32x2*)(part + ((it * 16 + l15) * 8 + wid) * 2) = (f32x2){sm, sq};
            }
            __syncthreads();
#pragma unroll
            for (int it = 0; it < 4; ++it) {
                const int i = it * 16 + l15;
                float sm = 0.f, sq = 0.f;
#pragma unroll
                for (int e = 0; e < 4; ++e) { const f32x4 v = *(LAS const f32x4*)(part + i * 16 + e * 4); sm += v.x; sq += v.y; sm += v.z; sq += v.w; }
                const float mean = sm * (1.0f / 256.0f), rs = rsqrtf(fmaxf(sq * (1.0f / 256.0f) - mean * mean, 0.f) + LN_EPS);
                const size_t r = (size_t)(b * T + n * 64 + i);
#pragma unroll
                for (int ct = 0; ct < 2; ++ct) {
                    const f32x4 o = (acc[ct][it] - mean) * rs; const u32x2 g2 = gt[ct][it];
                    u32x2 w; w.x = pkbf(fsilu(bf_lo(g2.x)) * o[0], fsilu(bf_hi(g2.x)) * o[1]); w.y = pkbf(fsilu(bf_lo(g2.y)) * o[2], fsilu(bf_hi(g2.y)) * o[3]);
                    *(u32x2*)(O2 + r * 2048 + h * 256 + wid * 32 + ct * 16 + 4 * kg) = w;
                }
            }
        }
#undef RET_LOAD
        float* dst = p.out() + O_RP + (size_t)(b * 8 + h) * 128 * 256;
#pragma unroll
        for (int dt = 0; dt < 8; ++dt)
#pragma unroll
            for (int ct = 0; ct < 2; ++ct)
#pragma unroll
                for (int r = 0; r < 4; ++r) dst[(size_t)(dt * 16 + 4 * kg + r) * 256 + wid * 32 + ct * 16 + l15] = S[dt][ct][r];
        return;
    }
    {
        LAS float* qs = (LAS float*)lds; LAS float* ks = qs + 128; LAS float* op = ks + 128;
        const int col = tid & 255, half = tid >> 8, d0 = half * 64;
        for (int it = bid - n_prompt; it < NS * 8; it += G - n_prompt) {
            const int h = it & 7, sq = it >> 3; const size_t rb = (size_t)(MPR + sq) * RIN;
            const float gamma = 1.0f - exp2f(-5.0f - (float)h);
            if (tid < 128) { qs[tid] = bf2f(PR[rb + h * 128 + tid]); ks[tid] = bf2f(PR[rb + 1024 + h * 128 + tid]); }
            const float v = bf2f(PR[rb + 2048 + h * 256 + col]);
            const float* s0 = p.in(5) + ((size_t)(sq * 8 + h) * 128 + d0) * 256 + col;
            float* dst = p.out() + O_RS + ((size_t)(sq * 8 + h) * 128 + d0) * 256 + col;
            __syncthreads();
            float o = 0.f;
#pragma unroll 8
            for (int dd = 0; dd < 64; ++dd) { const float sv = gamma * s0[(size_t)dd * 256] + ks[d0 + dd] * v; dst[(size_t)dd * 256] = sv; o += qs[d0 + dd] * sv; }
            op[half * 256 + col] = o;
            __syncthreads();
            if (tid < 64) {
                float ov[4]; float s = 0.f;
#pragma unroll
                for (int j = 0; j < 4; ++j) { ov[j] = op[lane + 64 * j] + op[256 + lane + 64 * j]; s += ov[j]; }
                const float mean = wave_sum(s) * (1.0f / 256.0f);
                float q = 0.f;
#pragma unroll
                for (int j = 0; j < 4; ++j) { ov[j] -= mean; q += ov[j] * ov[j]; }
                const float rs = rsqrtf(wave_sum(q) * (1.0f / 256.0f) + LN_EPS);
#pragma unroll
                for (int j = 0; j < 4; ++j) { const float gt = bf2f(PR[rb + 4096 + h * 256 + lane + 64 * j]); O2[(size_t)(MPR + sq) * 2048 + h * 256 + lane + 64 * j] = f2bf(fsilu(gt) * ov[j] * rs); }
            }
            __syncthreads();
        }
    }
}

__device__ void final_ln_phase(const Ctx& p, const bf16_t* y, const float* st, const float* lg, const float* lb) {
    const int tid = opaque_tid();
    for (size_t e = (size_t)blockIdx.x * 512 + tid; e < (size_t)MR * (D / 8); e += (size_t)gridDim.x * 512) {
        const int r = (int)(e >> 7), c0 = (int)(e & 127) * 8;
        float mu, rstd; ln_stats(st, r, mu, rstd);
        const u32x4 w = *(const u32x4*)(y + (size_t)r * D + c0);
        f32x4 x0 = (f32x4){bf_lo(w.x), bf_hi(w.x), bf_lo(w.y), bf_hi(w.y)}, x1 = (f32x4){bf_lo(w.z), bf_hi(w.z), bf_lo(w.w), bf_hi(w.w)};
        x0 = (x0 - mu) * rstd * *(const f32x4*)(lg + c0) + *(const f32x4*)(lb + c0);
        x1 = (x1 - mu) * rstd * *(const f32x4*)(lg + c0 + 4) + *(const f32x4*)(lb + c0 + 4);
        float* dst = p.out() + (r < MPR ? O_YP + (size_t)r * D : O_YS + (size_t)(r - MPR) * D) + c0;
        *(f32x4*)dst = x0; *(f32x4*)(dst + 4) = x1;
    }
}

__global__ void __launch_bounds__(512, 2) fwd_megakernel(Params kp) {
    extern __shared__ __attribute__((aligned(16))) unsigned char lds_raw[];
    LAS unsigned char* lds = (LAS unsigned char*)lds_raw;
    cg::grid_group grid = cg::this_grid();
    if (threadIdx.x == 0) {
        LAS unsigned long long* tb = (LAS unsigned long long*)(lds + PTAB_OFF);
#pragma unroll
        for (int i = 0; i < 20; ++i) tb[i] = (unsigned long long)kp.in[i];
        tb[20] = (unsigned long long)kp.out; tb[21] = (unsigned long long)kp.ws;
    }
    __syncthreads();
    Ctx p; p.tab = (const LAS unsigned*)(lds + PTAB_OFF);
    int ph0 = kp.ph_lo; bool need_sync = false;
    if (ph0 == 0) { if (EN(0)) prep_phase(p, lds); ph0 = 1; need_sync = true; }
    for (int pi = ph0; pi < kp.ph_hi; ++pi) {
        const int ph = pi <= 5 ? pi : (pi == 6 ? 19 : pi - 1);
        if (need_sync) grid.sync();
        need_sync = true;
        __syncthreads();
        if (ph == 5) { if (EN(5)) gdn_phase_a(p, lds); continue; }
        if (ph == 19) { if (EN(5)) gdn_phase_b(p, lds); continue; }
        if (ph == 10) { if (EN(10)) ret_scan_phase(p, lds); continue; }
        unsigned char* ws = p.ws();
        float* stats = (float*)(ws + WS_STATS);
        const float* ln_g = p.in(18); const float* ln_b = p.in(19);
#define YBUF(s) ((bf16_t*)(ws + (((s) & 1) ? WS_YB : WS_YA)))
#define STATS(s) (stats + (size_t)(s) * MP * 32)
        if (ph == 14) { if (EN(14)) pool_stencil_phase<3>(p, 1, YBUF(5), STATS(5), ln_g + 5 * D, ln_b + 5 * D, (bf16_t*)(ws + WS_O)); continue; }
        if (ph == 18) { if (EN(18)) final_ln_phase(p, YBUF(7), STATS(7), ln_g + 7 * D, ln_b + 7 * D); continue; }
        const int layer = ph <= 3 ? 0 : (ph <= 8 ? 1 : (ph <= 13 ? 2 : 3));
        int kind, lda = D, K = 1024, nN = 4, apn = 0, sin = 0, sout = 0, coff = 0;
        size_t aoff = WS_O, boff = 0;
        if (ph == 1 || ph == 15) { kind = ph == 1 ? E_RES_IN : E_RES_LN; K = 256; apn = 512; boff = WS_WPOOL + (size_t)(ph == 1 ? 0 : 1) * 4 * 65536 * 2; sin = 5; sout = ph == 1 ? 0 : 6; }
        else if (ph == 2 || ph == 7 || ph == 12 || ph == 16) { kind = E_SWIGLU; sin = 2 * layer; aoff = (sin & 1) ? WS_YB : WS_YA; boff = WS_W13 + (size_t)layer * 5632 * 1024 * 2; nN = 22; coff = layer * 5632; }
        else if (ph == 3 || ph == 8 || ph == 13 || ph == 17) { kind = E_RES_LN; sin = 2 * layer; sout = sin + 1; aoff = WS_BIG; lda = DFF; K = DFF; boff = WS_W2 + (size_t)layer * 1024 * 2816 * 2; }
        else if (ph == 4) { kind = E_GDN; sin = 1; aoff = WS_YB; boff = WS_WGI; nN = GINP / 256; coff = 4 * 5632; }
        else if (ph == 6) { kind = E_RES_LN; sin = 1; sout = 2; boff = WS_WGO; }
        else if (ph == 9) { kind = E_RET; sin = 3; aoff = WS_YB; boff = WS_WRI; nN = RIN / 256; coff = 4 * 5632 + GINP; }
        else   { kind = E_RES_LN; sin = 3; sout = 4; lda = 2048; K = 2048; boff = WS_WRO; }
        pg8::Gemm g{(const bf16_t*)(ws + aoff), (const bf16_t*)(ws + boff), lda, K, MP / 256, nN, apn};
        pg8::StaticOrder S; S.init(g.nM, g.nN, gridDim.x, blockIdx.x);
        if (kind == E_RES_IN) { if (EN(1)) { Epi<E_RES_IN> E{}; E.xp = p.in(0); E.xs = p.in(1); E.cscale = p.in(7); E.st_out = STATS(0); E.yout = YBUF(0); pg8::gemm_phase(lds, g, S, E); } }
        else if (kind == E_RES_LN) { if (EN(3)) { Epi<E_RES_LN> E{}; E.st_in = STATS(sin); E.yprev = YBUF(sin); E.lg = ln_g + (size_t)sin * D; E.lb = ln_b + (size_t)sin * D;
            E.cscale = ph == 15 ? p.in(7) + D : nullptr; E.st_out = STATS(sout); E.yout = YBUF(sout); pg8::gemm_phase(lds, g, S, E); } }
        else {
            const float* c1 = (const float*)(ws + WS_C1) + coff; const float* c2 = (const float*)(ws + WS_C2) + coff;
            if (kind == E_SWIGLU) { if (EN(2)) { Epi<E_SWIGLU> E{}; E.st_in = STATS(sin); E.c1 = c1; E.c2 = c2; E.ob = (bf16_t*)(ws + WS_BIG); pg8::gemm_phase(lds, g, S, E); } }
            else if (kind == E_GDN) { if (EN(4)) { Epi<E_GDN> E{}; E.st_in = STATS(sin); E.c1 = c1; E.c2 = c2; E.ob = (bf16_t*)(ws + WS_BIG); E.of = (float*)(ws + WS_PROJS); pg8::gemm_phase(lds, g, S, E); } }
            else { if (EN(9)) { Epi<E_RET> E{}; E.st_in = STATS(sin); E.c1 = c1; E.c2 = c2; E.ob = (bf16_t*)(ws + WS_BIG); E.rope = (const float*)(ws + WS_ROPE); pg8::gemm_phase(lds, g, S, E); } }
        }
    }
}

extern "C" void kernel_launch(void* const* d_in, const int* in_sizes, int n_in, void* d_out, int out_size, void* d_ws, size_t ws_size, hipStream_t stream) {
    static int grid = 0;
    if (grid == 0) {
        if (n_in != 20 || (size_t)out_size != O_END || ws_size < WS_END) { fprintf(stderr, "kernel_launch: unexpected shapes: n_in %d out %d (want %zu) ws %zu (want %zu)\n", n_in, out_size, (size_t)O_END, ws_size, (size_t)WS_END); grid = -1; return; }
        int dev = 0, cus = 0, per_cu = 0;
        hipGetDevice(&dev); hipDeviceGetAttribute(&cus, hipDeviceAttributeMultiprocessorCount, dev);
        if (hipFuncSetAttribute((const void*)fwd_megakernel, hipFuncAttributeMaxDynamicSharedMemorySize, LDS_BYTES) != hipSuccess) { fprintf(stderr, "kernel_launch: hipFuncSetAttribute failed\n"); grid = -1; return; }
        if (hipOccupancyMaxActiveBlocksPerMultiprocessor(&per_cu, (const void*)fwd_megakernel, 512, LDS_BYTES) != hipSuccess || per_cu < 1) { fprintf(stderr, "kernel_launch: occupancy query says %d\n", per_cu); per_cu = 1; }
        (void)hipGetLastError();
        grid = cus;
        fprintf(stderr, "kernel_launch: cus %d per_cu %d grid %d\n", cus, per_cu, grid);
    }
    if (grid < 0) return;
    Params p{};
    for (int i = 0; i < 20; ++i) p.in[i] = (const float*)d_in[i];
    p.out = (float*)d_out; p.ws = (unsigned char*)d_ws;
#if N_LAUNCHES == 1
    p.ph_lo = 0; p.ph_hi = NPH;
    void* args[] = {&p};
    hipError_t e = hipLaunchCooperativeKernel((const void*)fwd_megakernel, dim3(grid), dim3(512), args, LDS_BYTES, stream);
    if (e != hipSuccess) fprintf(stderr, "cooperative launch failed: %s (grid %d)\n", hipGetErrorString(e), grid);
#else
    for (int ph = 0; ph < NPH; ++ph) {
        p.ph_lo = ph; p.ph_hi = ph + 1;
        hipLaunchKernelGGL(fwd_megakernel, dim3(grid), dim3(512), LDS_BYTES, stream, p);
    }
#endif
}
```

Before: 4.157 ms.

## Restructure GEMM epilogues, pooling stencil, recurrent decode steps and fold pool scale into weights

The GEMM epilogue now loads LN statistics and gamma/beta/c1/c2 vectors once per block of rows and batches its global loads. The per-column pool scale is folded into the transposed weights during weight prep, which removes the cscale multiply from the epilogue. The pooling stencil is specialised per window size, keeps a register sliding window, and caches row LN stats in LDS. The decode-time DeltaNet and retention updates use f32x4 vectorised state access with cross-wave reductions, and weight prep is moved to overlap with these decode loops. It also adds a probe mask for timing individual phases, at the cost of higher register pressure and more code complexity.

```diff
diff --git a/kernel.hip b/kernel.hip
--- a/kernel.hip
+++ b/kernel.hip
@@ -11,6 +11,9 @@
 #define PH_MASK 0x7ffff
 #endif
 #define EN(x) (((PH_MASK) >> (x)) & 1)
+#ifndef PROBE_MASK
+#define PROBE_MASK 0
+#endif
 #define LAS __attribute__((address_space(3)))
 typedef unsigned short bf16_t;
 typedef short bf16x8 __attribute__((ext_vector_type(8)));
@@ -234,48 +237,80 @@
     const float* st_in; const float* c1; const float* c2;
     const float* xp; const float* xs;
     const bf16_t* yprev; const float* lg; const float* lb;
-    const float* cscale;
     float* st_out; bf16_t* yout;
     bf16_t* ob; float* of; const float* rope;
     __device__ __forceinline__ void operator()(const f32x4 (&acc)[2][2][4][2], const pg8::Unit& u, int wr, int wc, int fr, int fq) const {
-        const int rowb = u.pm * 256 + wr * 64 + fr;
-        const int colb = u.pn * 256 + wc * 32 + 8 * fq;
-#pragma unroll
-        for (int ai = 0; ai < 2; ++ai)
-#pragma unroll
-            for (int m = 0; m < 4; ++m) {
-                const int r = rowb + ai * 128 + m * 16;
-                float mu = 0.f, rstd = 1.f;
-                if constexpr (MODE != E_RES_IN) ln_stats4(st_in, r, fq, mu, rstd);
-                if constexpr (MODE < 2) {
-                    float s = 0.f, q = 0.f;
-#pragma unroll
-                    for (int bj = 0; bj < 2; ++bj) {
-                        const int c0 = colb + bj * 128;
-                        f32x4 x0, x1;
-                        if constexpr (MODE == E_RES_IN) {
-                            const float* src = (u.pm < MPR / 256 ? xp + (size_t)r * D : xs + (size_t)(r - MPR < NS ? r - MPR : NS - 1) * D);
-                            x0 = *(const f32x4*)(src + c0); x1 = *(const f32x4*)(src + c0 + 4);
-                        } else {
-                            const u32x4 w = *(const u32x4*)(yprev + (size_t)r * D + c0);
-                            x0 = (f32x4){bf_lo(w.x), bf_hi(w.x), bf_lo(w.y), bf_hi(w.y)}; x1 = (f32x4){bf_lo(w.z), bf_hi(w.z), bf_lo(w.w), bf_hi(w.w)};
-                            x0 = (x0 - mu) * rstd * *(const f32x4*)(lg + c0) + *(const f32x4*)(lb + c0); x1 = (x1 - mu) * rstd * *(const f32x4*)(lg + c0 + 4) + *(const f32x4*)(lb + c0 + 4);
+        int fr_ = fr, fq_ = fq; asm volatile("" : "+v"(fr_), "+v"(fq_));
+        const int rowb = u.pm * 256 + wr * 64 + fr_;
+        const int colb = u.pn * 256 + wc * 32 + 8 * fq_;
+#pragma unroll
+        for (int hb = 0; hb < 2; ++hb) {
+            float mu[4], rstd[4];
+            if constexpr (MODE != E_RES_IN) {
+                f32x4 sv[4][2];
+#pragma unroll
+                for (int m = 0; m < 4; ++m) { const f32x4* sp = (const f32x4*)(st_in + 32 * (size_t)(rowb + hb * 128 + m * 16)) + 2 * fq; sv[m][0] = sp[0]; sv[m][1] = sp[1]; }
+#pragma unroll
+                for (int m = 0; m < 4; ++m) {
+                    float s = (sv[m][0].x + sv[m][0].z) + (sv[m][1].x + sv[m][1].z), q = (sv[m][0].y + sv[m][0].w) + (sv[m][1].y + sv[m][1].w);
+                    s += __shfl_xor(s, 16); q += __shfl_xor(q, 16); s += __shfl_xor(s, 32); q += __shfl_xor(q, 32);
+                    ln_finish(s, q, mu[m], rstd[m]);
+                }
+                asm volatile("" ::: "memory");
+            }
+            if constexpr (MODE < 2) {
+                float ssum[4], ssq[4];
+#pragma unroll
+                for (int m = 0; m < 4; ++m) { ssum[m] = 0.f; ssq[m] = 0.f; }
+#pragma unroll
+                for (int bj = 0; bj < 2; ++bj) {
+                    const int c0 = colb + bj * 128;
+                    f32x4 g0, g1, b0, b1;
+                    if constexpr (MODE == E_RES_LN) { g0 = *(const f32x4*)(lg + c0); g1 = *(const f32x4*)(lg + c0 + 4); b0 = *(const f32x4*)(lb + c0); b1 = *(const f32x4*)(lb + c0 + 4); }
+                    constexpr int RB = MODE == E_RES_LN ? 2 : 4;
+#pragma unroll
+                    for (int m0 = 0; m0 < 4; m0 += RB) {
+                        f32x4 xa[MODE == E_RES_IN ? RB : 1], xb[MODE == E_RES_IN ? RB : 1]; u32x4 xw[MODE == E_RES_IN ? 1 : RB];
+#pragma unroll
+                        for (int mm = 0; mm < RB; ++mm) {
+                            const int r = rowb + hb * 128 + (m0 + mm) * 16;
+                            if constexpr (MODE == E_RES_IN) {
+                                const float* src = (u.pm < MPR / 256 ? xp + (size_t)r * D : xs + (size_t)(r - MPR < NS ? r - MPR : NS - 1) * D);
+                                xa[mm] = *(const f32x4*)(src + c0); xb[mm] = *(const f32x4*)(src + c0 + 4);
+                            } else xw[mm] = *(const u32x4*)(yprev + (size_t)r * D + c0);
                         }
-                        f32x4 a0 = acc[ai][bj][m][0], a1 = acc[ai][bj][m][1];
-                        if (cscale) { a0 *= *(const f32x4*)(cscale + c0); a1 *= *(const f32x4*)(cscale + c0 + 4); }
-                        const f32x4 y0 = x0 * DN_ALPHA + a0, y1 = x1 * DN_ALPHA + a1;
-                        u32x4 o; o.x = cvt_pk_bf16(y0[0], y0[1]); o.y = cvt_pk_bf16(y0[2], y0[3]); o.z = cvt_pk_bf16(y1[0], y1[1]); o.w = cvt_pk_bf16(y1[2], y1[3]);
-                        *(u32x4*)(yout + (size_t)r * D + c0) = o;
-                        s += (y0[0] + y0[1]) + (y0[2] + y0[3]) + (y1[0] + y1[1]) + (y1[2] + y1[3]);
-                        q += (y0[0] * y0[0] + y0[1] * y0[1]) + (y0[2] * y0[2] + y0[3] * y0[3]) + (y1[0] * y1[0] + y1[1] * y1[1]) + (y1[2] * y1[2] + y1[3] * y1[3]);
+#pragma unroll
+                        for (int mm = 0; mm < RB; ++mm) {
+                            const int m = m0 + mm, r = rowb + hb * 128 + m * 16;
+                            f32x4 v0, v1;
+                            if constexpr (MODE == E_RES_IN) { v0 = xa[mm]; v1 = xb[mm]; }
+                            else { const u32x4 w = xw[mm];
+                                v0 = (f32x4){bf_lo(w.x), bf_hi(w.x), bf_lo(w.y), bf_hi(w.y)}; v1 = (f32x4){bf_lo(w.z), bf_hi(w.z), bf_lo(w.w), bf_hi(w.w)};
+                                v0 = (v0 - mu[m]) * rstd[m] * g0 + b0; v1 = (v1 - mu[m]) * rstd[m] * g1 + b1; }
+                            const f32x4 y0 = v0 * DN_ALPHA + acc[hb][bj][m][0], y1 = v1 * DN_ALPHA + acc[hb][bj][m][1];
+                            u32x4 o; o.x = cvt_pk_bf16(y0[0], y0[1]); o.y = cvt_pk_bf16(y0[2], y0[3]); o.z = cvt_pk_bf16(y1[0], y1[1]); o.w = cvt_pk_bf16(y1[2], y1[3]);
+                            *(u32x4*)(yout + (size_t)r * D + c0) = o;
+                            ssum[m] += (y0[0] + y0[1]) + (y0[2] + y0[3]) + (y1[0] + y1[1]) + (y1[2] + y1[3]);
+                            ssq[m] += (y0[0] * y0[0] + y0[1] * y0[1]) + (y0[2] * y0[2] + y0[3] * y0[3]) + (y1[0] * y1[0] + y1[1] * y1[1]) + (y1[2] * y1[2] + y1[3] * y1[3]);
+                        }
+                        asm volatile("" ::: "memory");
                     }
+                }
+#pragma unroll
+                for (int m = 0; m < 4; ++m) {
+                    float s = ssum[m], q = ssq[m];
                     s += __shfl_xor(s, 16); s += __shfl_xor(s, 32); q += __shfl_xor(q, 16); q += __shfl_xor(q, 32);
-                    if (fq == 0) *(f32x2*)(st_out + 32 * (size_t)r + 2 * (u.pn * 4 + wc)) = (f32x2){s, q};
-                } else {
-#pragma unroll
-                    for (int bj = 0; bj < 2; ++bj) {
-                        const int c0 = colb + bj * 128;
-                        const f32x4 h0 = (acc[ai][bj][m][0] - *(const f32x4*)(c1 + c0) * mu) * rstd + *(const f32x4*)(c2 + c0), h1 = (acc[ai][bj][m][1] - *(const f32x4*)(c1 + c0 + 4) * mu) * rstd + *(const f32x4*)(c2 + c0 + 4);
+                    if (fq == 0) *(f32x2*)(st_out + 32 * (size_t)(rowb + hb * 128 + m * 16) + 2 * (u.pn * 4 + wc)) = (f32x2){s, q};
+                }
+            } else {
+#pragma unroll
+                for (int bj = 0; bj < 2; ++bj) {
+                    const int c0 = colb + bj * 128;
+                    const f32x4 k10 = *(const f32x4*)(c1 + c0), k11 = *(const f32x4*)(c1 + c0 + 4), k20 = *(const f32x4*)(c2 + c0), k21 = *(const f32x4*)(c2 + c0 + 4);
+#pragma unroll
+                    for (int m = 0; m < 4; ++m) {
+                        const int r = rowb + hb * 128 + m * 16;
+                        const f32x4 h0 = (acc[hb][bj][m][0] - k10 * mu[m]) * rstd[m] + k20, h1 = (acc[hb][bj][m][1] - k11 * mu[m]) * rstd[m] + k21;
                         if constexpr (MODE == E_SWIGLU) {
                             u32x2 o; o.x = cvt_pk_bf16(fsilu(h0[0]) * h0[1], fsilu(h0[2]) * h0[3]); o.y = cvt_pk_bf16(fsilu(h1[0]) * h1[1], fsilu(h1[2]) * h1[3]);
                             *(u32x2*)(ob + (size_t)r * DFF + (c0 >> 1)) = o;
@@ -289,22 +324,23 @@
                         } else {
                             if (u.pn < 8) {
                                 const int pidx = r < MPR ? (r & (T - 1)) : T;
-                                const int hb = c0 & ~127, i0 = (c0 & 127) >> 1;
+                                const int hd = c0 & ~127, i0 = (c0 & 127) >> 1;
                                 const f32x4 t0 = *(const f32x4*)(rope + ((size_t)pidx * 64 + i0) * 2), t1 = *(const f32x4*)(rope + ((size_t)pidx * 64 + i0) * 2 + 4);
                                 const float sc = c0 >= 1024 ? 0.088388347648318f : 1.0f;
                                 const float a0 = (h0[0] * t0[0] - h0[1] * t0[1]) * sc, a1 = (h0[2] * t0[2] - h0[3] * t0[3]) * sc, a2 = (h1[0] * t1[0] - h1[1] * t1[1]) * sc, a3 = (h1[2] * t1[2] - h1[3] * t1[3]) * sc;
                                 const float e0 = (h0[0] * t0[1] + h0[1] * t0[0]) * sc, e1 = (h0[2] * t0[3] + h0[3] * t0[2]) * sc, e2 = (h1[0] * t1[1] + h1[1] * t1[0]) * sc, e3 = (h1[2] * t1[3] + h1[3] * t1[2]) * sc;
                                 u32x2 o1, o2; o1.x = cvt_pk_bf16(a0, a1); o1.y = cvt_pk_bf16(a2, a3); o2.x = cvt_pk_bf16(e0, e1); o2.y = cvt_pk_bf16(e2, e3);
-                                *(u32x2*)(ob + (size_t)r * RIN + hb + i0) = o1; *(u32x2*)(ob + (size_t)r * RIN + hb + 64 + i0) = o2;
+                                *(u32x2*)(ob + (size_t)r * RIN + hd + i0) = o1; *(u32x2*)(ob + (size_t)r * RIN + hd + 64 + i0) = o2;
                             } else {
                                 u32x4 o; o.x = cvt_pk_bf16(h0[0], h0[1]); o.y = cvt_pk_bf16(h0[2], h0[3]); o.z = cvt_pk_bf16(h1[0], h1[1]); o.w = cvt_pk_bf16(h1[2], h1[3]);
                                 *(u32x4*)(ob + (size_t)r * RIN + c0) = o;
                             }
                         }
                     }
+                    asm volatile("" ::: "memory");
                 }
-                asm volatile("" ::: "memory");
-            }
+            }
+        }
     }
 };
 
@@ -316,7 +352,7 @@
 }
 template <int MAP>
 __device__ __forceinline__ void transpose_tile(int tid, LAS float* tile, const float* __restrict__ src, int Nsrc, int K, int k0, int j0, bf16_t* __restrict__ dst,
-                                               const float* __restrict__ g, const float* __restrict__ b, float& s1, float& s2) {
+                                               const float* __restrict__ g, const float* __restrict__ b, float& s1, float& s2, const float* __restrict__ ns = nullptr) {
 #pragma unroll
     for (int p = 0; p < 2; ++p) {
         const int idx = tid + p * 512, kk = idx >> 4, j4 = (idx & 15) * 4;
@@ -327,11 +363,12 @@
     __syncthreads();
     const int jj = tid >> 3, kc = tid & 7, j = j0 + jj;
     const int n = map_col<MAP>(j);
+    const float nsc = ns ? ns[j] : 1.0f;
     unsigned w[4];
 #pragma unroll
     for (int e = 0; e < 4; ++e) {
         const int ka = kc * 8 + 2 * e;
-        const float v0 = tile[ka * 65 + jj], v1 = tile[(ka + 1) * 65 + jj];
+        const float v0 = tile[ka * 65 + jj] * nsc, v1 = tile[(ka + 1) * 65 + jj] * nsc;
         float g0 = 1.f, g1 = 1.f;
         if (g) { g0 = g[k0 + ka]; g1 = g[k0 + ka + 1]; }
         w[e] = cvt_pk_bf16(v0 * g0, v1 * g1);
@@ -351,68 +388,105 @@
     if ((tid & 7) == 0 && j < Nsrc) { const int n = map_col<MAP>(j); c1[n] = s1; c2[n] = s2; }
 }
 
+template <int LAYER, int WIN>
+__device__ __forceinline__ void stencil_block(const float* __restrict__ xin, const bf16_t* __restrict__ y, LAS const float* mr, const f32x2 g2, const f32x2 b2,
+                                              int rb, int t0, int c, bf16_t* __restrict__ apool, float* __restrict__ npool  ) {
+    f32x2 x[32 + WIN - 1];
+#pragma unroll
+    for (int i = 0; i < 32 + WIN - 1; ++i) {
+        const int t = t0 - (WIN - 1) + i;
+        x[i] = (f32x2){0.f, 0.f};
+        if (t >= 0) {
+            if constexpr (LAYER == 0) x[i] = *(const f32x2*)(xin + (size_t)(rb + t) * D + c);
+            else { const unsigned w = *(const unsigned*)(y + (size_t)(rb + t) * D + c); const float mu = mr[(t - t0 + 15) * 2], rs = mr[(t - t0 + 15) * 2 + 1];
+                x[i].x = (bf_lo(w) - mu) * rs * g2.x + b2.x; x[i].y = (bf_hi(w) - mu) * rs * g2.y + b2.y; }
+        }
+    }
+    f32x2 s = (f32x2){0.f, 0.f};
+#pragma unroll
+    for (int j = 0; j < WIN - 1; ++j) s += x[j];
+#pragma unroll
+    for (int i = 0; i < 32; ++i) {
+        const int t = t0 + i; const f32x2 xv = x[WIN - 1 + i];
+        s += xv;
+        const float inv = 1.0f / (float)(t + 1 < WIN ? t + 1 : WIN);
+        const f32x2 pv = s * inv - xv;
+        *(unsigned*)(apool + (size_t)(rb + t) * D + c) = cvt_pk_bf16(pv.x, pv.y);
+        if (t >= T - PBUF) *(f32x2*)(npool + (size_t)(t - (T - PBUF)) * D + c) = xv;
+        s -= x[i];
+    }
+}
 template <int LAYER>
-__device__ __forceinline__ f32x2 pool_x(const float* xin, const bf16_t* y, const float* st, const f32x2 g2, const f32x2 b2, int r, int c) {
-    if constexpr (LAYER == 0) { return *(const f32x2*)(xin + (size_t)r * D + c); }
-    else { float mu, rstd; ln_stats(st, r, mu, rstd); const unsigned w = *(const unsigned*)(y + (size_t)r * D + c); f32x2 v; v.x = (bf_lo(w) - mu) * rstd * g2.x + b2.x; v.y = (bf_hi(w) - mu) * rstd * g2.y + b2.y; return v; }
-}
-template <int LAYER>
-__device__ void pool_stencil_phase(const Ctx& p, int li  , const bf16_t* y, const float* st, const float* lg, const float* lb, bf16_t* apool) {
+__device__ void pool_stencil_phase(const Ctx& p, LAS unsigned char* lds, int li  , const bf16_t* y, const float* st, const float* lg, const float* lb, bf16_t* apool) {
     const int tid = opaque_tid(), c = tid * 2;
     const int win = 2 << (c >> 8);
+    LAS float* mr = (LAS float*)lds;
     f32x2 g2 = (f32x2){1.f, 1.f}, b2 = (f32x2){0.f, 0.f};
     if constexpr (LAYER != 0) { g2 = *(const f32x2*)(lg + c); b2 = *(const f32x2*)(lb + c); }
     const float* xp = p.in(0);
     float* out = p.out();
     for (int item = blockIdx.x; item < NB * 64; item += gridDim.x) {
         const int b = item >> 6, t0 = (item & 63) * 32, rb = b * T;
-        f32x2 s = (f32x2){0.f, 0.f};
-        for (int j = 1; j < win; ++j) if (t0 - j >= 0) { const f32x2 v = pool_x<LAYER>(xp, y, st, g2, b2, rb + t0 - j, c); s += v; }
-        for (int t = t0; t < t0 + 32; ++t) {
-            const f32x2 xv = pool_x<LAYER>(xp, y, st, g2, b2, rb + t, c);
-            s += xv;
-            const float inv = 1.0f / (float)(t + 1 < win ? t + 1 : win);
-            const f32x2 pv = s * inv - xv;
-            *(unsigned*)(apool + (size_t)(rb + t) * D + c) = cvt_pk_bf16(pv.x, pv.y);
-            if (t >= T - PBUF) *(f32x2*)(out + O_PP + ((size_t)(li * NB + b) * PBUF + (t - (T - PBUF))) * D + c) = xv;
-            if (t - win + 1 >= 0) { const f32x2 v = pool_x<LAYER>(xp, y, st, g2, b2, rb + t - win + 1, c); s -= v; }
+        if constexpr (LAYER != 0) {
+            __syncthreads();
+            if (tid < 47 && t0 - 15 + tid >= 0) { float mu, rs; ln_stats(st, rb + t0 - 15 + tid, mu, rs); mr[tid * 2] = mu; mr[tid * 2 + 1] = rs; }
+            __syncthreads();
         }
+        float* npool = out + O_PP + (size_t)(li * NB + b) * PBUF * D;
+        if (win == 2) stencil_block<LAYER, 2>(xp, y, mr, g2, b2, rb, t0, c, apool, npool);
+        else if (win == 4) stencil_block<LAYER, 4>(xp, y, mr, g2, b2, rb, t0, c, apool, npool);
+        else if (win == 8) stencil_block<LAYER, 8>(xp, y, mr, g2, b2, rb, t0, c, apool, npool);
+        else stencil_block<LAYER, 16>(xp, y, mr, g2, b2, rb, t0, c, apool, npool);
     }
     const float* spool = p.in(2) + (size_t)li * NS * PBUF * D;
     for (int i = blockIdx.x; i < NS; i += gridDim.x) {
+        f32x2 bufv[PBUF];
+#pragma unroll
+        for (int q = 0; q < PBUF; ++q) bufv[q] = *(const f32x2*)(spool + ((size_t)i * PBUF + q) * D + c);
         f32x2 xv;
-        if constexpr (LAYER == 0) xv = *(const f32x2*)(p.in(1) + (size_t)i * D + c); else xv = pool_x<LAYER>(nullptr, y, st, g2, b2, MPR + i, c);
+        if constexpr (LAYER == 0) xv = *(const f32x2*)(p.in(1) + (size_t)i * D + c);
+        else { float mu, rs; ln_stats(st, MPR + i, mu, rs); const unsigned w = *(const unsigned*)(y + (size_t)(MPR + i) * D + c); xv.x = (bf_lo(w) - mu) * rs * g2.x + b2.x; xv.y = (bf_hi(w) - mu) * rs * g2.y + b2.y; }
         f32x2 s = xv;
-        for (int j = 1; j < win; ++j) s += *(const f32x2*)(spool + ((size_t)i * PBUF + (PBUF - j)) * D + c);
+#pragma unroll
+        for (int j = 1; j < 16; ++j) if (j < win) s += bufv[PBUF - j];
         const f32x2 pv = s * (1.0f / (float)win) - xv;
         *(unsigned*)(apool + (size_t)(MPR + i) * D + c) = cvt_pk_bf16(pv.x, pv.y);
         float* dst = out + O_PS + ((size_t)(li * NS + i) * PBUF) * D + c;
-        for (int q = 0; q < PBUF - 1; ++q) *(f32x2*)(dst + (size_t)q * D) = *(const f32x2*)(spool + ((size_t)i * PBUF + q + 1) * D + c);
+#pragma unroll
+        for (int q = 0; q < PBUF - 1; ++q) *(f32x2*)(dst + (size_t)q * D) = bufv[q + 1];
         *(f32x2*)(dst + (size_t)(PBUF - 1) * D) = xv;
     }
 }
 
-__device__ void prep_phase(const Ctx& p, LAS unsigned char* lds) {
+__device__ __forceinline__ void weight_prep(const Ctx& p, LAS unsigned char* lds, int tid, int stage, int wg, int nwg) {
     LAS float* tile = (LAS float*)lds;
     unsigned char* ws = p.ws();
-    const int G = gridDim.x, bid = blockIdx.x, tid = opaque_tid();
     float* c1 = (float*)(ws + WS_C1); float* c2 = (float*)(ws + WS_C2);
     const float* ln_g = p.in(18); const float* ln_b = p.in(19);
     float d1 = 0.f, d2 = 0.f;
-    for (int t = bid; t < 4 * 88 + 65 + 96; t += G) {
-        if (t < 352) { const int mi = t / 88, jt = t % 88;
+    const int nstrip = stage == 0 ? 88 + 65 : (stage == 1 ? 88 + 96 : 176);
+    for (int t = wg; t < nstrip; t += nwg) {
+        if (stage == 0 && t >= 88) { fold_strip<0>(tid, tile, p.in(8), GIN, (t - 88) * 64, (bf16_t*)(ws + WS_WGI), ln_g + 1 * D, ln_b + 1 * D, c1 + 4 * 5632, c2 + 4 * 5632); }
+        else if (stage == 1 && t >= 88) { fold_strip<2>(tid, tile, p.in(14), RIN, (t - 88) * 64, (bf16_t*)(ws + WS_WRI), ln_g + 3 * D, ln_b + 3 * D, c1 + 4 * 5632 + GINP, c2 + 4 * 5632 + GINP); }
+        else { const int mi = stage == 2 ? 2 + t / 88 : stage, jt = t % 88;
             fold_strip<1>(tid, tile, p.in(16) + (size_t)mi * 1024 * 5632, 5632, jt * 64, (bf16_t*)(ws + WS_W13) + (size_t)mi * 5632 * 1024, ln_g + (size_t)(mi * 2) * D, ln_b + (size_t)(mi * 2) * D, c1 + mi * 5632, c2 + mi * 5632); }
-        else if (t < 352 + 65) { fold_strip<0>(tid, tile, p.in(8), GIN, (t - 352) * 64, (bf16_t*)(ws + WS_WGI), ln_g + 1 * D, ln_b + 1 * D, c1 + 4 * 5632, c2 + 4 * 5632); }
-        else { fold_strip<2>(tid, tile, p.in(14), RIN, (t - 417) * 64, (bf16_t*)(ws + WS_WRI), ln_g + 3 * D, ln_b + 3 * D, c1 + 4 * 5632 + GINP, c2 + 4 * 5632 + GINP); }
-    }
-    for (int t = bid; t < 8 * 16; t += G) { const int mi = t >> 4, tt = t & 15;
-        transpose_tile<0>(tid, tile, p.in(6) + (size_t)mi * 65536, 256, 256, (tt >> 2) * 64, (tt & 3) * 64, (bf16_t*)(ws + WS_WPOOL) + (size_t)mi * 65536, nullptr, nullptr, d1, d2); }
-    for (int t = bid; t < 4 * 44 * 16; t += G) { const int mi = t / 704, tt = t % 704, kt = tt / 16, jt = tt % 16;
-        transpose_tile<0>(tid, tile, p.in(17) + (size_t)mi * 2816 * 1024, 1024, 2816, kt * 64, jt * 64, (bf16_t*)(ws + WS_W2) + (size_t)mi * 1024 * 2816, nullptr, nullptr, d1, d2); }
-    for (int t = bid; t < 16 * 16; t += G) { const int kt = t / 16, jt = t % 16;
-        transpose_tile<0>(tid, tile, p.in(13), 1024, 1024, kt * 64, jt * 64, (bf16_t*)(ws + WS_WGO), nullptr, nullptr, d1, d2); }
-    for (int t = bid; t < 32 * 16; t += G) { const int kt = t / 16, jt = t % 16;
-        transpose_tile<0>(tid, tile, p.in(15), 1024, 2048, kt * 64, jt * 64, (bf16_t*)(ws + WS_WRO), nullptr, nullptr, d1, d2); }
+    }
+    const int nw2 = stage == 2 ? 1408 : 704, ntile = nw2 + (stage == 0 ? 64 + 256 : (stage == 1 ? 512 : 64));
+    for (int t = (wg + nwg - nstrip % nwg) % nwg; t < ntile; t += nwg) {
+        const float* src; bf16_t* dst; int Nsrc, K, kt, jt; const float* ns = nullptr;
+        if (t < nw2) { const int mi = (stage == 2 ? 2 : stage) + t / 704, tt = t % 704; kt = tt / 16; jt = tt % 16; src = p.in(17) + (size_t)mi * 2816 * 1024; dst = (bf16_t*)(ws + WS_W2) + (size_t)mi * 1024 * 2816; Nsrc = 1024; K = 2816; }
+        else { const int u = t - nw2;
+            if (stage == 1) { kt = u / 16; jt = u % 16; src = p.in(15); dst = (bf16_t*)(ws + WS_WRO); Nsrc = 1024; K = 2048; }
+            else if (u < 64) { const int mi = (stage == 2 ? 4 : 0) + (u >> 4), tt = u & 15; kt = tt >> 2; jt = tt & 3; src = p.in(6) + (size_t)mi * 65536; dst = (bf16_t*)(ws + WS_WPOOL) + (size_t)mi * 65536; Nsrc = 256; K = 256; ns = p.in(7) + (size_t)mi * 256; }
+            else { const int v = u - 64; kt = v / 16; jt = v % 16; src = p.in(13); dst = (bf16_t*)(ws + WS_WGO); Nsrc = 1024; K = 1024; } }
+        transpose_tile<0>(tid, tile, src, Nsrc, K, kt * 64, jt * 64, dst, nullptr, nullptr, d1, d2, ns);
+    }
+}
+
+__device__ void prep_phase(const Ctx& p, LAS unsigned char* lds) {
+    unsigned char* ws = p.ws();
+    const int G = gridDim.x, bid = blockIdx.x, tid = opaque_tid();
+    weight_prep(p, lds, tid, 0, bid, G);
     for (size_t i = (size_t)bid * 512 + tid; i < (size_t)(GINP - GIN) * 1024 / 8; i += (size_t)G * 512) ((u32x4*)((bf16_t*)(ws + WS_WGI) + (size_t)GIN * 1024))[i] = (u32x4){0u, 0u, 0u, 0u};
     float* rope = (float*)(ws + WS_ROPE);
     for (int e = bid * 512 + tid; e < 2049 * 64; e += G * 512) {
@@ -421,7 +495,7 @@
         const double rev = pos * freq * 0.15915494309189535; const float fr = (float)(rev - floor(rev));
         rope[2 * e] = __builtin_amdgcn_cosf(fr); rope[2 * e + 1] = __builtin_amdgcn_sinf(fr);
     }
-    pool_stencil_phase<0>(p, 0, nullptr, nullptr, nullptr, nullptr, (bf16_t*)(ws + WS_O));
+    pool_stencil_phase<0>(p, lds, 0, nullptr, nullptr, nullptr, nullptr, (bf16_t*)(ws + WS_O));
 }
 
 typedef short s16x4 __attribute__((ext_vector_type(4)));
@@ -660,11 +734,15 @@
 #pragma unroll
             for (int r = 0; r < 4; ++r) dst[(size_t)(dt * 16 + 4 * kg + r) * 128 + wid * 16 + l15] = S[dt][r];
     } else {
-        LAS float* qs = (LAS float*)lds; LAS float* ks = qs + 128; LAS float* vs = ks + 128; LAS float* ob = vs + 128; LAS float* sc = ob + 128;
-        const int col = wid * 16 + l15, d0 = kg * 32;
+        LAS float* qs = (LAS float*)lds; LAS float* ks = qs + 128; LAS float* vs = ks + 128; LAS float* sc = vs + 128; LAS float* red = sc + 16;
+        const int c4 = (tid & 31) * 4, grp = tid >> 5, d0 = grp * 8;
         const float* convw = p.in(9); const float* sconv = p.in(3);
         for (int it = bid - n_prompt; it < NS * 8; it += G - n_prompt) {
             const int h = it & 7, sq = it >> 3, r = MPR + sq;
+            const f32x4* s0 = (const f32x4*)(p.in(4) + ((size_t)(sq * 8 + h) * 128 + d0) * 128 + c4);
+            f32x4 Sv[8];
+#pragma unroll
+            for (int dd = 0; dd < 8; ++dd) Sv[dd] = s0[(size_t)dd * 32];
             if (tid < 384) {
                 const int part = tid >> 7, dd = tid & 127, gch = part * 1024 + h * 128 + dd;
                 float a = convw[3 * CCH + gch] * bf2f(PROJ[(size_t)r * 4096 + gch]);
@@ -674,10 +752,6 @@
             }
             if (tid == 0) { const float x = PROJS[(size_t)r * 16 + 8 + h] + p.in(11)[h]; const float sp = x > 20.f ? x : log1pf(__expf(x));
                 sc[0] = fsigmoid(PROJS[(size_t)r * 16 + h]); sc[1] = __expf(-__expf(p.in(10)[h]) * sp); }
-            const float* s0 = p.in(4) + ((size_t)(sq * 8 + h) * 128 + d0) * 128 + col;
-            float S[32];
-#pragma unroll
-            for (int dd = 0; dd < 32; ++dd) S[dd] = s0[(size_t)dd * 128];
             __syncthreads();
             if (wid == 0) {
                 float q0 = qs[lane], q1 = qs[64 + lane], k0 = ks[lane], k1 = ks[64 + lane];
@@ -688,26 +762,33 @@
                 if (lane == 0) sc[2] = dt;
             }
             __syncthreads();
-            float rp = 0.f, pp = 0.f;
-#pragma unroll
-            for (int dd = 0; dd < 32; ++dd) { rp += ks[d0 + dd] * S[dd]; pp += qs[d0 + dd] * S[dd]; }
-            rp += __shfl_xor(rp, 16); rp += __shfl_xor(rp, 32); pp += __shfl_xor(pp, 16); pp += __shfl_xor(pp, 32);
+            f32x4 rp = (f32x4){0.f, 0.f, 0.f, 0.f}, pp = rp;
+#pragma unroll
+            for (int dd = 0; dd < 8; ++dd) { rp += Sv[dd] * ks[d0 + dd]; pp += Sv[dd] * qs[d0 + dd]; }
+            *(LAS f32x4*)(red + grp * 128 + c4) = rp; *(LAS f32x4*)(red + 2048 + grp * 128 + c4) = pp;
+            __syncthreads();
+            rp = (f32x4){0.f, 0.f, 0.f, 0.f}; pp = rp;
+#pragma unroll
+            for (int g2 = 0; g2 < 16; ++g2) { rp += *(LAS const f32x4*)(red + g2 * 128 + c4); pp += *(LAS const f32x4*)(red + 2048 + g2 * 128 + c4); }
             const float beta = sc[0], a = sc[1], qk = sc[2];
-            const float vnew = beta * (vs[col] - a * rp);
-            float* dst = p.out() + O_GS + ((size_t)(sq * 8 + h) * 128 + d0) * 128 + col;
-#pragma unroll
-            for (int dd = 0; dd < 32; ++dd) dst[(size_t)dd * 128] = a * S[dd] + ks[d0 + dd] * vnew;
-            if (kg == 0) ob[col] = a * pp + qk * vnew;
-            __syncthreads();
-            if (wid == 0) {
-                const float o0 = ob[lane], o1 = ob[64 + lane];
-                const float rn = rsqrtf(wave_sum(o0 * o0 + o1 * o1) * (1.0f / 128.0f) + RMS_EPS);
-                const float z0 = bf2f(PROJ[(size_t)r * 4096 + 3072 + h * 128 + lane]), z1 = bf2f(PROJ[(size_t)r * 4096 + 3072 + h * 128 + 64 + lane]);
-                O[(size_t)r * D + h * 128 + lane] = f2bf(o0 * rn * norm_g[lane] * fsilu(z0));
-                O[(size_t)r * D + h * 128 + 64 + lane] = f2bf(o1 * rn * norm_g[64 + lane] * fsilu(z1));
+            const f32x4 vnew = (*(LAS const f32x4*)(vs + c4) - rp * a) * beta;
+            f32x4* dst = (f32x4*)(p.out() + O_GS + ((size_t)(sq * 8 + h) * 128 + d0) * 128 + c4);
+#pragma unroll
+            for (int dd = 0; dd < 8; ++dd) dst[(size_t)dd * 32] = Sv[dd] * a + vnew * ks[d0 + dd];
+            if (tid < 32) {
+                const f32x4 o = pp * a + vnew * qk;
+                float ss = (o[0] * o[0] + o[1] * o[1]) + (o[2] * o[2] + o[3] * o[3]);
+#pragma unroll
+                for (int x = 16; x >= 1; x >>= 1) ss += __shfl_xor(ss, x);
+                const float rn = rsqrtf(ss * (1.0f / 128.0f) + RMS_EPS);
+                const u32x2 zw = *(const u32x2*)(PROJ + (size_t)r * 4096 + 3072 + h * 128 + c4);
+                const f32x4 ng4 = *(const f32x4*)(norm_g + c4);
+                u32x2 w; w.x = pkbf(o[0] * rn * ng4[0] * fsilu(bf_lo(zw.x)), o[1] * rn * ng4[1] * fsilu(bf_hi(zw.x))); w.y = pkbf(o[2] * rn * ng4[2] * fsilu(bf_lo(zw.y)), o[3] * rn * ng4[3] * fsilu(bf_hi(zw.y)));
+                *(u32x2*)(O + (size_t)r * D + h * 128 + c4) = w;
             }
             __syncthreads();
         }
+        weight_prep(p, lds, tid, 1, bid - n_prompt, G - n_prompt);
     }
     const float* sconv2 = p.in(3);
     for (int idx = bid * 512 + tid; idx < NB * 3 * CCH; idx += G * 512) { const int b2 = idx / (3 * CCH), j = (idx / CCH) % 3, ch = idx % CCH;
@@ -845,34 +926,38 @@
     }
     {
         LAS float* qs = (LAS float*)lds; LAS float* ks = qs + 128; LAS float* op = ks + 128;
-        const int col = tid & 255, half = tid >> 8, d0 = half * 64;
+        const int c4 = (tid & 63) * 4, dw = wid * 16;
         for (int it = bid - n_prompt; it < NS * 8; it += G - n_prompt) {
             const int h = it & 7, sq = it >> 3; const size_t rb = (size_t)(MPR + sq) * RIN;
             const float gamma = 1.0f - exp2f(-5.0f - (float)h);
+            const f32x4* s0 = (const f32x4*)(p.in(5) + ((size_t)(sq * 8 + h) * 128 + dw) * 256 + c4);
+            f32x4 Sv[16];
+#pragma unroll
+            for (int dd = 0; dd < 16; ++dd) Sv[dd] = s0[(size_t)dd * 64];
             if (tid < 128) { qs[tid] = bf2f(PR[rb + h * 128 + tid]); ks[tid] = bf2f(PR[rb + 1024 + h * 128 + tid]); }
-            const float v = bf2f(PR[rb + 2048 + h * 256 + col]);
-            const float* s0 = p.in(5) + ((size_t)(sq * 8 + h) * 128 + d0) * 256 + col;
-            float* dst = p.out() + O_RS + ((size_t)(sq * 8 + h) * 128 + d0) * 256 + col;
-            __syncthreads();
-            float o = 0.f;
-#pragma unroll 8
-            for (int dd = 0; dd < 64; ++dd) { const float sv = gamma * s0[(size_t)dd * 256] + ks[d0 + dd] * v; dst[(size_t)dd * 256] = sv; o += qs[d0 + dd] * sv; }
-            op[half * 256 + col] = o;
+            const u32x2 vw = *(const u32x2*)(PR + rb + 2048 + h * 256 + c4);
+            const f32x4 v = (f32x4){bf_lo(vw.x), bf_hi(vw.x), bf_lo(vw.y), bf_hi(vw.y)};
+            __syncthreads();
+            f32x4* dst = (f32x4*)(p.out() + O_RS + ((size_t)(sq * 8 + h) * 128 + dw) * 256 + c4);
+            f32x4 o = (f32x4){0.f, 0.f, 0.f, 0.f};
+#pragma unroll
+            for (int dd = 0; dd < 16; ++dd) { const f32x4 sv = Sv[dd] * gamma + v * ks[dw + dd]; dst[(size_t)dd * 64] = sv; o += sv * qs[dw + dd]; }
+            *(LAS f32x4*)(op + wid * 256 + c4) = o;
             __syncthreads();
             if (tid < 64) {
-                float ov[4]; float s = 0.f;
-#pragma unroll
-                for (int j = 0; j < 4; ++j) { ov[j] = op[lane + 64 * j] + op[256 + lane + 64 * j]; s += ov[j]; }
-                const float mean = wave_sum(s) * (1.0f / 256.0f);
-                float q = 0.f;
-#pragma unroll
-                for (int j = 0; j < 4; ++j) { ov[j] -= mean; q += ov[j] * ov[j]; }
-                const float rs = rsqrtf(wave_sum(q) * (1.0f / 256.0f) + LN_EPS);
-#pragma unroll
-                for (int j = 0; j < 4; ++j) { const float gt = bf2f(PR[rb + 4096 + h * 256 + lane + 64 * j]); O2[(size_t)(MPR + sq) * 2048 + h * 256 + lane + 64 * j] = f2bf(fsilu(gt) * ov[j] * rs); }
+                f32x4 ov = (f32x4){0.f, 0.f, 0.f, 0.f};
+#pragma unroll
+                for (int w8 = 0; w8 < 8; ++w8) ov += *(LAS const f32x4*)(op + w8 * 256 + c4);
+                const float mean = wave_sum((ov[0] + ov[1]) + (ov[2] + ov[3])) * (1.0f / 256.0f);
+                ov -= mean;
+                const float rs = rsqrtf(wave_sum((ov[0] * ov[0] + ov[1] * ov[1]) + (ov[2] * ov[2] + ov[3] * ov[3])) * (1.0f / 256.0f) + LN_EPS);
+                const u32x2 gw = *(const u32x2*)(PR + rb + 4096 + h * 256 + c4);
+                u32x2 w; w.x = pkbf(fsilu(bf_lo(gw.x)) * ov[0] * rs, fsilu(bf_hi(gw.x)) * ov[1] * rs); w.y = pkbf(fsilu(bf_lo(gw.y)) * ov[2] * rs, fsilu(bf_hi(gw.y)) * ov[3] * rs);
+                *(u32x2*)(O2 + (size_t)(MPR + sq) * 2048 + h * 256 + c4) = w;
             }
             __syncthreads();
         }
+        weight_prep(p, lds, tid, 2, bid - n_prompt, G - n_prompt);
     }
 }
 
@@ -904,8 +989,16 @@
     Ctx p; p.tab = (const LAS unsigned*)(lds + PTAB_OFF);
     int ph0 = kp.ph_lo; bool need_sync = false;
     if (ph0 == 0) { if (EN(0)) prep_phase(p, lds); ph0 = 1; need_sync = true; }
+#if PROBE_MASK
+    if (PROBE_MASK & 1) { grid.sync(); prep_phase(p, lds); }
+    for (int pi2 = 2 * ph0; pi2 < 2 * kp.ph_hi; ++pi2) {
+        const int pi = pi2 >> 1;
+        const int ph = pi <= 5 ? pi : (pi == 6 ? 19 : pi - 1);
+        if ((pi2 & 1) && !((PROBE_MASK >> ph) & 1)) continue;
+#else
     for (int pi = ph0; pi < kp.ph_hi; ++pi) {
         const int ph = pi <= 5 ? pi : (pi == 6 ? 19 : pi - 1);
+#endif
         if (need_sync) grid.sync();
         need_sync = true;
         __syncthreads();
@@ -917,7 +1010,7 @@
         const float* ln_g = p.in(18); const float* ln_b = p.in(19);
 #define YBUF(s) ((bf16_t*)(ws + (((s) & 1) ? WS_YB : WS_YA)))
 #define STATS(s) (stats + (size_t)(s) * MP * 32)
-        if (ph == 14) { if (EN(14)) pool_stencil_phase<3>(p, 1, YBUF(5), STATS(5), ln_g + 5 * D, ln_b + 5 * D, (bf16_t*)(ws + WS_O)); continue; }
+        if (ph == 14) { if (EN(14)) pool_stencil_phase<3>(p, lds, 1, YBUF(5), STATS(5), ln_g + 5 * D, ln_b + 5 * D, (bf16_t*)(ws + WS_O)); continue; }
         if (ph == 18) { if (EN(18)) final_ln_phase(p, YBUF(7), STATS(7), ln_g + 7 * D, ln_b + 7 * D); continue; }
         const int layer = ph <= 3 ? 0 : (ph <= 8 ? 1 : (ph <= 13 ? 2 : 3));
         int kind, lda = D, K = 1024, nN = 4, apn = 0, sin = 0, sout = 0, coff = 0;
@@ -931,9 +1024,9 @@
         else   { kind = E_RES_LN; sin = 3; sout = 4; lda = 2048; K = 2048; boff = WS_WRO; }
         pg8::Gemm g{(const bf16_t*)(ws + aoff), (const bf16_t*)(ws + boff), lda, K, MP / 256, nN, apn};
         pg8::StaticOrder S; S.init(g.nM, g.nN, gridDim.x, blockIdx.x);
-        if (kind == E_RES_IN) { if (EN(1)) { Epi<E_RES_IN> E{}; E.xp = p.in(0); E.xs = p.in(1); E.cscale = p.in(7); E.st_out = STATS(0); E.yout = YBUF(0); pg8::gemm_phase(lds, g, S, E); } }
+        if (kind == E_RES_IN) { if (EN(1)) { Epi<E_RES_IN> E{}; E.xp = p.in(0); E.xs = p.in(1); E.st_out = STATS(0); E.yout = YBUF(0); pg8::gemm_phase(lds, g, S, E); } }
         else if (kind == E_RES_LN) { if (EN(3)) { Epi<E_RES_LN> E{}; E.st_in = STATS(sin); E.yprev = YBUF(sin); E.lg = ln_g + (size_t)sin * D; E.lb = ln_b + (size_t)sin * D;
-            E.cscale = ph == 15 ? p.in(7) + D : nullptr; E.st_out = STATS(sout); E.yout = YBUF(sout); pg8::gemm_phase(lds, g, S, E); } }
+            E.st_out = STATS(sout); E.yout = YBUF(sout); pg8::gemm_phase(lds, g, S, E); } }
         else {
             const float* c1 = (const float*)(ws + WS_C1) + coff; const float* c2 = (const float*)(ws + WS_C2) + coff;
             if (kind == E_SWIGLU) { if (EN(2)) { Epi<E_SWIGLU> E{}; E.st_in = STATS(sin); E.c1 = c1; E.c2 = c2; E.ob = (bf16_t*)(ws + WS_BIG); pg8::gemm_phase(lds, g, S, E); } }
```

Measured after the change: 3.478 ms. 1.2x faster.
